# Optimization experiments

Measured on AMD Instinct MI355X. Metric: run time of the kernel, lower is better.

Reference implementation:

```python
"""Hybrid parallel-branch decoder trunk (Griffin-style gated merge of four causal token mixers).

Inputs:
  x          (BATCH, SEQ, D_MODEL) float32 residual stream
  norm_g     (DEPTH, D_MODEL)               pre-mixer RMSNorm gains
  w_in       (DEPTH, D_MODEL, IN_COLS)      single combined input projection (all branches + merge gates)
  pool_w     (DEPTH, N_GROUPS, GROUP_W, GROUP_W)  per-group linear map of the pooling mixer
  pool_scale (DEPTH, BRANCH_W)              per-channel scale of the pooling mixer
  conv_w     (DEPTH, CONV_K, BRANCH_W)      depthwise conv (width 31) of the Conformer module
  conv_b     (DEPTH, BRANCH_W)
  conv_ln_g, conv_ln_b (DEPTH, BRANCH_W)    channel LayerNorm after the depthwise conv
  sgu_ln_g, sgu_ln_b   (DEPTH, BRANCH_W)    LayerNorm on the gMLP v half
  sgu_w      (DEPTH, N_GROUPS, CHUNK, CHUNK) per-group causal position-mixing matrices
  sgu_b      (DEPTH, N_GROUPS, CHUNK)       per-position bias of the spatial gating unit
  sc_w       (DEPTH, SHORT_K, BRANCH_W)     depthwise width-3 short conv
  w_branch   (DEPTH, N_BRANCH, BRANCH_W, D_MODEL) per-branch projection to D_MODEL
  w_o        (DEPTH, D_MODEL, D_MODEL)      single output projection after the gated merge
  final_g    (D_MODEL,)                     final RMSNorm gain
Output: (BATCH, SEQ, D_MODEL)
"""
import jax, jax.numpy as jnp
from jax import lax

D_MODEL = 1024
BATCH = 32
SEQ = 2048
DEPTH = 2

N_BRANCH = 4
BRANCH_W = D_MODEL // 2
N_GROUPS = 4
GROUP_W = BRANCH_W // N_GROUPS
POOL_WINDOWS = (2, 4, 8, 16)
CONV_K = 31
SHORT_K = 3
CHUNK = 128
N_PIECES = 12
N_BRANCH_COLS = N_PIECES * BRANCH_W
IN_COLS = N_BRANCH_COLS + N_BRANCH * D_MODEL
RMS_EPS = 1e-6
LN_EPS = 1e-5


def rms_norm(x, g):
    xf = x.astype(jnp.float32)
    y = xf * lax.rsqrt(jnp.mean(xf * xf, axis=-1, keepdims=True) + RMS_EPS)
    return (y * g.astype(jnp.float32)).astype(x.dtype)


def layer_norm(x, g, b):
    xf = x.astype(jnp.float32)
    mu = jnp.mean(xf, axis=-1, keepdims=True)
    var = jnp.mean(jnp.square(xf - mu), axis=-1, keepdims=True)
    y = (xf - mu) * lax.rsqrt(var + LN_EPS)
    return (y * g.astype(jnp.float32) + b.astype(jnp.float32)).astype(x.dtype)


def causal_dwconv(x, w):
    k, c = w.shape
    return lax.conv_general_dilated(
        x, w[:, None, :].astype(x.dtype), window_strides=(1,), padding=[(k - 1, 0)],
        dimension_numbers=("NWC", "WIO", "NWC"), feature_group_count=c)


def pool_mixer(xa, pool_w, pool_scale):
    b, s, _ = xa.shape
    xf = xa.astype(jnp.float32)
    csum = jnp.cumsum(xf, axis=1)
    t = jnp.arange(1, s + 1, dtype=jnp.float32)
    groups = []
    for j, win in enumerate(POOL_WINDOWS):
        cj = csum[..., j * GROUP_W:(j + 1) * GROUP_W]
        prev = jnp.pad(cj, ((0, 0), (win, 0), (0, 0)))[:, :s]
        mean = (cj - prev) / jnp.minimum(t, float(win))[None, :, None]
        groups.append(mean - xf[..., j * GROUP_W:(j + 1) * GROUP_W])
    pooled = jnp.stack(groups, axis=2)
    mixed = jnp.einsum("bsgc,gcd->bsgd", pooled, pool_w.astype(jnp.float32))
    return (mixed.reshape(b, s, BRANCH_W) * pool_scale.astype(jnp.float32)).astype(xa.dtype)


def conformer_conv(a, gb, conv_w, conv_b, ln_g, ln_b):
    y = a * jax.nn.sigmoid(gb)
    y = causal_dwconv(y, conv_w) + conv_b.astype(y.dtype)
    return jax.nn.silu(layer_norm(y, ln_g, ln_b))


def spatial_gating(u, v, ln_g, ln_b, sgu_w, sgu_b):
    b, s, _ = u.shape
    v = layer_norm(v, ln_g, ln_b).reshape(b, s // CHUNK, CHUNK, N_GROUPS, GROUP_W)
    mask = jnp.tril(jnp.ones((CHUNK, CHUNK), dtype=v.dtype))
    ws = sgu_w.astype(v.dtype) * mask[None]
    sp = jnp.einsum("gts,bnsgc->bntgc", ws, v) + sgu_b.T.astype(v.dtype)[None, None, :, :, None]
    return u * sp.reshape(b, s, BRANCH_W)


def short_gated_conv(bg, cg, xs, sc_w):
    return bg * causal_dwconv(cg * xs, sc_w)


def setup_inputs(seed: int = 0) -> dict:
    key = jax.random.key(seed)
    ks = jax.random.split(key, 20)
    f32 = jnp.float32
    nrm = lambda k, shape, scale: jax.random.normal(k, shape, f32) * scale
    return {
        "x": jax.random.normal(ks[0], (BATCH, SEQ, D_MODEL), f32),
        "norm_g": 1.0 + nrm(ks[1], (DEPTH, D_MODEL), 0.02),
        "w_in": nrm(ks[2], (DEPTH, D_MODEL, IN_COLS), D_MODEL ** -0.5),
        "pool_w": nrm(ks[3], (DEPTH, N_GROUPS, GROUP_W, GROUP_W), GROUP_W ** -0.5),
        "pool_scale": 1.0 + nrm(ks[4], (DEPTH, BRANCH_W), 0.02),
        "conv_w": nrm(ks[5], (DEPTH, CONV_K, BRANCH_W), CONV_K ** -0.5),
        "conv_b": nrm(ks[6], (DEPTH, BRANCH_W), 0.01),
        "conv_ln_g": 1.0 + nrm(ks[7], (DEPTH, BRANCH_W), 0.02),
        "conv_ln_b": nrm(ks[8], (DEPTH, BRANCH_W), 0.01),
        "sgu_ln_g": 1.0 + nrm(ks[9], (DEPTH, BRANCH_W), 0.02),
        "sgu_ln_b": nrm(ks[10], (DEPTH, BRANCH_W), 0.01),
        "sgu_w": nrm(ks[11], (DEPTH, N_GROUPS, CHUNK, CHUNK), CHUNK ** -0.5),
        "sgu_b": 1.0 + nrm(ks[12], (DEPTH, N_GROUPS, CHUNK), 0.01),
        "sc_w": nrm(ks[13], (DEPTH, SHORT_K, BRANCH_W), SHORT_K ** -0.5),
        "w_branch": nrm(ks[14], (DEPTH, N_BRANCH, BRANCH_W, D_MODEL), BRANCH_W ** -0.5),
        "w_o": nrm(ks[15], (DEPTH, D_MODEL, D_MODEL), D_MODEL ** -0.5),
        "final_g": 1.0 + nrm(ks[16], (D_MODEL,), 0.02),
    }


def reference(x, norm_g, w_in, pool_w, pool_scale, conv_w, conv_b, conv_ln_g, conv_ln_b,
              sgu_ln_g, sgu_ln_b, sgu_w, sgu_b, sc_w, w_branch, w_o, final_g):
    b, s, d = x.shape
    for l in range(DEPTH):
        h = rms_norm(x, norm_g[l])
        proj = jnp.einsum("bsd,dk->bsk", h, w_in[l].astype(h.dtype))
        (p_x, p_gate, c_a, c_b, c_gate, g_u, g_v, g_gate,
         s_b, s_c, s_x, s_gate) = jnp.split(proj[..., :N_BRANCH_COLS], N_PIECES, axis=-1)
        merge_gates = jax.nn.sigmoid(proj[..., N_BRANCH_COLS:].reshape(b, s, N_BRANCH, d))

        z_pool = pool_mixer(p_x, pool_w[l], pool_scale[l]) * jax.nn.silu(p_gate)
        z_conv = conformer_conv(c_a, c_b, conv_w[l], conv_b[l], conv_ln_g[l], conv_ln_b[l]) * jax.nn.silu(c_gate)
        z_sgu = spatial_gating(g_u, g_v, sgu_ln_g[l], sgu_ln_b[l], sgu_w[l], sgu_b[l]) * jax.nn.silu(g_gate)
        z_sc = short_gated_conv(s_b, s_c, s_x, sc_w[l]) * jax.nn.silu(s_gate)

        z = jnp.stack([z_pool, z_conv, z_sgu, z_sc], axis=2)
        branch_out = jnp.einsum("bsnc,ncd->bsnd", z, w_branch[l].astype(z.dtype))
        merged = jnp.sum(merge_gates * branch_out, axis=2)
        x = x + jnp.einsum("bsd,de->bse", merged, w_o[l].astype(merged.dtype))
    return rms_norm(x, final_g)
```

## Files before the change

kernel.hip:

```cpp
#include <hip/hip_runtime.h>
#include <hip/hip_cooperative_groups.h>
#include <cstdio>
namespace cg = cooperative_groups;

#ifndef MULTI_LAUNCH
#define MULTI_LAUNCH 0
#endif

#ifndef REP_N
#define REP_N 1
#endif
#ifndef REP_A
#define REP_A 1
#endif
#ifndef REP_B
#define REP_B 1
#endif
#ifndef REP_C
#define REP_C 1
#endif
#define REP_M0 1
#define REP_M1 1
#define REP_M2 1
#define REP_M3 1
#define LAS __attribute__((address_space(3)))
typedef unsigned short bf16_t;
typedef short bf16x8 __attribute__((ext_vector_type(8)));
typedef float f32x4 __attribute__((ext_vector_type(4)));
typedef float f32x2 __attribute__((ext_vector_type(2)));
typedef unsigned u32x4 __attribute__((ext_vector_type(4)));
typedef unsigned u32x2 __attribute__((ext_vector_type(2)));

constexpr int DM = 1024, SEQ = 2048, NTOK = 32 * 2048, DEPTH = 2, BWID = 512, INC = 10240, GATE0 = 6144;
constexpr int PP = 6144;
constexpr int NS = 1, TS = NTOK / NS;
constexpr int LDS_BYTES = 139264;
constexpr int VP = 1040;

struct Params {
    const float* in[17];
    float* out;
    unsigned char* ws;
    int ts, ns, ph_lo, ph_hi;
    unsigned long long o_win, o_wb, o_wo, o_pw, o_sw, o_h, o_z, o_bar, o_proj;
};

__device__ __forceinline__ int otid() { int t = threadIdx.x; asm volatile("" : "+v"(t)); return t; }
__device__ __forceinline__ unsigned cvt_pk_bf16(float lo, float hi) { unsigned r; asm volatile("v_cvt_pk_bf16_f32 %0, %1, %2" : "=v"(r) : "v"(lo), "v"(hi)); return r; }
__device__ __forceinline__ bf16_t f2bf(float f) { unsigned u = __float_as_uint(f); u += 0x7FFFu + ((u >> 16) & 1u); return (bf16_t)(u >> 16); }
__device__ __forceinline__ void unpack8(const u32x4 v, float (&f)[8]) {
    f[0] = __uint_as_float(v.x << 16); f[1] = __uint_as_float(v.x & 0xffff0000u); f[2] = __uint_as_float(v.y << 16); f[3] = __uint_as_float(v.y & 0xffff0000u);
    f[4] = __uint_as_float(v.z << 16); f[5] = __uint_as_float(v.z & 0xffff0000u); f[6] = __uint_as_float(v.w << 16); f[7] = __uint_as_float(v.w & 0xffff0000u);
}
__device__ __forceinline__ u32x4 pack8(const float (&f)[8]) { u32x4 r; r.x = cvt_pk_bf16(f[0], f[1]); r.y = cvt_pk_bf16(f[2], f[3]); r.z = cvt_pk_bf16(f[4], f[5]); r.w = cvt_pk_bf16(f[6], f[7]); return r; }
__device__ __forceinline__ void unpack4(const u32x2 v, float (&f)[4]) { f[0] = __uint_as_float(v.x << 16); f[1] = __uint_as_float(v.x & 0xffff0000u); f[2] = __uint_as_float(v.y << 16); f[3] = __uint_as_float(v.y & 0xffff0000u); }
__device__ __forceinline__ float sigm(float x) { return __builtin_amdgcn_rcpf(1.0f + __expf(-x)); }
__device__ __forceinline__ float silu(float x) { return x * sigm(x); }
__device__ __forceinline__ void load8f(const float* p, float (&f)[8]) { const f32x4 a = *(const f32x4*)p, b = *(const f32x4*)(p + 4); f[0] = a[0]; f[1] = a[1]; f[2] = a[2]; f[3] = a[3]; f[4] = b[0]; f[5] = b[1]; f[6] = b[2]; f[7] = b[3]; }
__device__ __forceinline__ float wave_sum(float v) {
#pragma unroll
    for (int o = 32; o >= 1; o >>= 1) v += __shfl_xor(v, o);
    return v;
}
__device__ __forceinline__ u32x2 tr_read(unsigned lds_addr) { u32x2 r; asm volatile("ds_read_b64_tr_b16 %0, %1\n\ts_waitcnt lgkmcnt(0)" : "=&v"(r) : "v"(lds_addr) : "memory"); return r; }

namespace pg8 {
constexpr int BM = 256, BK = 64, HALF = 128, HTB = HALF * BK * 2, STAGE_BYTES = 8 * HTB, NXCD = 8, WGM = 8;
__device__ __forceinline__ int lds_byte(int r, int c) { const int st = (r >> 4) * 2 + (c >> 5), rr = r & 15, cc = c & 31, ob = rr * 64 + cc * 2; return st * 1024 + (ob ^ (((ob >> 9) & 1) << 5)); }
__device__ __forceinline__ void stage_rc(int b, int& R, int& C) { const int st = b / 1024, sb = b % 1024, swz = sb ^ (((sb >> 9) & 1) << 5); R = (st >> 1) * 16 + swz / 64; C = (st & 1) * 32 + (swz % 64) / 2; }
__device__ __forceinline__ int perm32(int rho) { const int n = rho >> 4, i = rho & 15; return 8 * (i >> 2) + 4 * n + (i & 3); }

struct Unit { int pm, pn, br; };
struct Gemm { const bf16_t* A; const bf16_t* Bt; };

template <int NM, int NN, int NBR>
struct Order {
    int G, c;
    __device__ __forceinline__ bool next(int i, Unit& u) const {
        constexpr int nwg = NM * NN;
        const int ti = i / NBR;
        const long L = (long)ti * G + c; if (L >= nwg) return false;
        int wgid = (int)L; { constexpr int q = nwg / NXCD, r = nwg % NXCD; const int xcd = wgid % NXCD, off = wgid / NXCD; wgid = (xcd < r ? xcd * (q + 1) : r * (q + 1) + (xcd - r) * q) + off; }
        constexpr int nig = WGM * NN; const int gid = wgid / nig, fm = gid * WGM, gsz = (NM - fm) < WGM ? (NM - fm) : WGM;
        u.pm = fm + ((wgid % nig) % gsz); u.pn = (wgid % nig) / gsz; u.br = i % NBR; return true;
    }
    __device__ __forceinline__ void brow(const Unit& u, int& r0, int& r1) const { r0 = u.pn * BM; r1 = r0 + HALF; }
    __device__ __forceinline__ size_t aoff(const Unit&) const { return 0; }
};
struct OrderC : Order<TS / 256, DM / 256, 4> {
    __device__ __forceinline__ size_t aoff(const Unit& u) const { const int slot = (u.br == 0) ? 1 : (u.br == 1) ? 3 : (u.br == 2) ? 4 : 6; return (size_t)slot * TS * BWID * 2; }
};
struct OrderA : Order<TS / 256, INC / 256, 1> {
    __device__ __forceinline__ void brow(const Unit& u, int& r0, int& r1) const {
        const int pn = u.pn;
        if (pn < 8) { const int pc = pn >> 1; const int piece = (pc == 0) ? 0 : (pc == 1) ? 1 : (pc == 2) ? 4 : 6; r0 = piece * 512 + (pn & 1) * 256; r1 = r0 + HALF; }
        else if (pn < 24) { const int q = (pn - 8) >> 2, sub = (pn - 8) & 3; const int pa = (q == 0) ? 2 : (q == 1) ? 9 : (q == 2) ? 8 : 5, pb = (q == 0) ? 3 : (q == 1) ? 10 : (q == 2) ? 11 : 7;
            r0 = pa * 512 + HALF * sub; r1 = pb * 512 + HALF * sub; }
        else { r0 = pn * BM; r1 = r0 + HALF; }
    }
};

struct EpiProj {
    static constexpr bool PERM = true;
    static __device__ __forceinline__ bool zero_after(const Unit&) { return true; }
    bf16_t* O; bf16_t* G;
    __device__ __forceinline__ void operator()(f32x4 (&acc)[2][2][4][2], const Unit& u, int wr, int wc, int fr_, int fq) const {
        int fr = fr_; asm volatile("" : "+v"(fr));
        if (u.pn < 8) {
            const int pc = u.pn >> 1; const int slot = (pc == 0) ? 0 : (pc == 1) ? 1 : (pc == 2) ? 3 : 5;
            const int row0 = u.pm * BM + wr * 64 + fr, col0 = (u.pn & 1) * BM + wc * 32 + 8 * fq;
            bf16_t* Op = O + (size_t)slot * TS * BWID;
#pragma unroll
            for (int ai = 0; ai < 2; ++ai)
#pragma unroll
                for (int m = 0; m < 4; ++m) { bf16_t* rowp = Op + (size_t)(row0 + ai * HALF + m * 16) * BWID + col0;
#pragma unroll
                    for (int bj = 0; bj < 2; ++bj) { const f32x4 v0 = acc[ai][bj][m][0], v1 = acc[ai][bj][m][1];
                        u32x4 w; w.x = cvt_pk_bf16(v0[0], v0[1]); w.y = cvt_pk_bf16(v0[2], v0[3]); w.z = cvt_pk_bf16(v1[0], v1[1]); w.w = cvt_pk_bf16(v1[2], v1[3]);
                        __builtin_nontemporal_store(w, (u32x4*)(rowp + bj * HALF)); } }
        } else if (u.pn < GATE0 / BM) {
            const int q = (u.pn - 8) >> 2, sub = (u.pn - 8) & 3; const int slot = (q == 0) ? 2 : (q == 1) ? 7 : (q == 2) ? 6 : 4;
            const int row0 = u.pm * BM + wr * 64 + fr, col0 = sub * HALF + wc * 32 + 8 * fq;
            bf16_t* Op = O + (size_t)slot * TS * BWID;
#pragma unroll
            for (int ai = 0; ai < 2; ++ai)
#pragma unroll
                for (int m = 0; m < 4; ++m) {
                    float f[8];
#pragma unroll
                    for (int n = 0; n < 2; ++n)
#pragma unroll
                        for (int j = 0; j < 4; ++j) { const float av = acc[ai][0][m][n][j], bv = acc[ai][1][m][n][j];
                            const float sg = __builtin_amdgcn_rcpf(1.0f + __builtin_amdgcn_exp2f(bv));
                            f[n * 4 + j] = av * ((q == 1) ? bv : (q == 0) ? sg : bv * sg); }
                    __builtin_nontemporal_store(pack8(f), (u32x4*)(Op + (size_t)(row0 + ai * HALF + m * 16) * BWID + col0)); }
        } else {
            unsigned char* gb = (unsigned char*)G + ((size_t)u.pm * 16 + (u.pn - GATE0 / BM)) * 65536 + (((wr * 4 + wc) * 4 + fq) * 16 + fr) * 16;
#pragma unroll
            for (int ai = 0; ai < 2; ++ai)
#pragma unroll
                for (int m = 0; m < 4; ++m) {
                    u32x4 w;
#pragma unroll
                    for (int bj = 0; bj < 2; ++bj)
#pragma unroll
                        for (int n = 0; n < 2; ++n) { unsigned q = 0u;
#pragma unroll
                            for (int j = 0; j < 4; ++j) q = __builtin_amdgcn_cvt_pk_u8_f32(fmaxf(__builtin_amdgcn_rcpf(__builtin_fmaf(__builtin_amdgcn_exp2f(acc[ai][bj][m][n][j]), 1.0f / 255.0f, 1.0f / 255.0f)), 1.0f), j, q);
                            w[bj * 2 + n] = q; }
                    __builtin_nontemporal_store(w, (u32x4*)(gb + (ai * 4 + m) * 8192)); }
        }
    }
};
struct EpiGate {
    static constexpr bool PERM = true;
    static __device__ __forceinline__ bool zero_after(const Unit& u) { return u.br == 3; }
    const bf16_t* G; bf16_t* merged;
    __device__ __forceinline__ void operator()(f32x4 (&acc)[2][2][4][2], const Unit& u, int wr, int wc, int fr_, int fq) const {
        int fr = fr_; asm volatile("" : "+v"(fr));
        const int lrow0 = wr * 64 + fr, lcol0 = wc * 32 + 8 * fq;
        const int br = u.br;
        const bool lastb = (br == 3);
        const unsigned char* gp0 = (const unsigned char*)G + ((size_t)u.pm * 16 + br * 4 + u.pn) * 65536 + (((wr * 4 + wc) * 4 + fq) * 16 + fr) * 16;
        const unsigned char* gnp = lastb ? gp0 : gp0 + 4 * 65536;
        u32x4 gc[2][4], gn[2][4];
#pragma unroll
        for (int ai = 0; ai < 2; ++ai)
#pragma unroll
            for (int m = 0; m < 4; ++m) { gc[ai][m] = *(const u32x4*)(gp0 + (ai * 4 + m) * 8192); gn[ai][m] = (u32x4){0u, 0u, 0u, 0u}; if (!lastb) gn[ai][m] = *(const u32x4*)(gnp + (ai * 4 + m) * 8192); }
#pragma unroll
        for (int ai = 0; ai < 2; ++ai)
#pragma unroll
            for (int m = 0; m < 4; ++m)
#pragma unroll
                for (int bj = 0; bj < 2; ++bj) {
#pragma unroll
                    for (int n = 0; n < 2; ++n) {
                        const unsigned c = gc[ai][m][bj * 2 + n], d = gn[ai][m][bj * 2 + n];
                        float fc[4], fd[4];
                        fc[0] = (float)(c & 0xffu); fc[1] = (float)((c >> 8) & 0xffu); fc[2] = (float)((c >> 16) & 0xffu); fc[3] = (float)(c >> 24);
                        fd[0] = (float)(d & 0xffu); fd[1] = (float)((d >> 8) & 0xffu); fd[2] = (float)((d >> 16) & 0xffu); fd[3] = (float)(d >> 24);
#pragma unroll
                        for (int j = 0; j < 4; ++j) acc[ai][bj][m][n][j] *= fc[j] * (lastb ? (1.0f / 255.0f) : __builtin_amdgcn_rcpf(fd[j]));
                    }
                    if (lastb) { const f32x4 v0 = acc[ai][bj][m][0], v1 = acc[ai][bj][m][1];
                        u32x4 w; w.x = cvt_pk_bf16(v0[0], v0[1]); w.y = cvt_pk_bf16(v0[2], v0[3]); w.z = cvt_pk_bf16(v1[0], v1[1]); w.w = cvt_pk_bf16(v1[2], v1[3]);
                        *(u32x4*)(merged + ((size_t)u.pm * BM + lrow0 + ai * HALF + m * 16) * DM + u.pn * BM + lcol0 + bj * HALF) = w; }
                }
    }
};
struct EpiRes {
    static constexpr bool PERM = false;
    static __device__ __forceinline__ bool zero_after(const Unit&) { return true; }
    const float* res; float* C; int ldc;
    __device__ __forceinline__ void operator()(const f32x4 (&acc)[2][2][4][2], const Unit& u, int wr, int wc, int fr_, int fq) const {
        int fr = fr_; asm volatile("" : "+v"(fr));
        const int row0 = u.pm * BM + wr * 64 + fr, col0 = u.pn * BM + wc * 32 + 4 * fq;
#pragma unroll
        for (int ai = 0; ai < 2; ++ai)
#pragma unroll
            for (int m = 0; m < 4; ++m) { const size_t off = (size_t)(row0 + ai * HALF + m * 16) * ldc + col0;
                f32x4 rv[2][2];
#pragma unroll
                for (int bj = 0; bj < 2; ++bj)
#pragma unroll
                    for (int n = 0; n < 2; ++n) rv[bj][n] = *(const f32x4*)(res + off + bj * HALF + n * 16);
#pragma unroll
                for (int bj = 0; bj < 2; ++bj)
#pragma unroll
                    for (int n = 0; n < 2; ++n) *(f32x4*)(C + off + bj * HALF + n * 16) = acc[ai][bj][m][n] + rv[bj][n]; }
    }
};

template <int K, size_t B_BR, class Epi, class Sched>
__device__ __forceinline__ void gemm_phase(LAS unsigned char* lds, const Gemm g, const Sched& S, const Epi& E) {
    const int tid = otid(), wid = __builtin_amdgcn_readfirstlane(tid >> 6), lane = tid & 63, wr = wid >> 2, wc = wid & 3, fr = lane & 15, fq = lane >> 4;
    constexpr int nt = K / BK;
    unsigned voffA[2], voffB[2];
#pragma unroll
    for (int i = 0; i < 2; ++i) { int R, C; stage_rc(tid * 16 + i * 8192, R, C); const int Rb = Epi::PERM ? ((R & ~31) + perm32(R & 31)) : R;
        voffA[i] = (unsigned)(R * K + C) * 2u; voffB[i] = (unsigned)(Rb * K + C) * 2u; }
    constexpr size_t kstep = (size_t)(BK * 2);
    constexpr size_t hstep = (size_t)HALF * K * 2;
    constexpr size_t tstep = 2 * hstep;
    const unsigned ldsw = (unsigned)wid * 1024u;
    const int aoff = lds_byte(wr * 64 + fr, fq * 8), boff = lds_byte(wc * 32 + fr, fq * 8);
#define PG8_SA(b, h) (((b) * 2 + (h)) * HTB)
#define PG8_SB(b, h) ((4 + (b) * 2 + (h)) * HTB)
#define PG8_STAGE(bufoff, gbase, voff) do { _Pragma("unroll") for (int _i = 0; _i < 2; ++_i) \
        __builtin_amdgcn_global_load_lds((const unsigned*)((const char*)(gbase) + (voff)[_i]), (LAS unsigned*)(lds + (bufoff) + ldsw + _i * 8192), 16, 0, 0); } while (0)
#define PG8_LDA(dst, b, h) do { _Pragma("unroll") for (int m = 0; m < 4; ++m) _Pragma("unroll") for (int k = 0; k < 2; ++k) dst[m][k] = *(const LAS bf16x8*)(lds + PG8_SA(b, h) + aoff + m * 2048 + k * 1024); } while (0)
#define PG8_LDB(dst, b, h) do { _Pragma("unroll") for (int n = 0; n < 2; ++n) _Pragma("unroll") for (int k = 0; k < 2; ++k) dst[n][k] = *(const LAS bf16x8*)(lds + PG8_SB(b, h) + boff + n * 2048 + k * 1024); } while (0)
#define PG8_MMA(ai, bj, At, Bt) do { __builtin_amdgcn_s_setprio(1); _Pragma("unroll") for (int m = 0; m < 4; ++m) _Pragma("unroll") for (int n = 0; n < 2; ++n) _Pragma("unroll") for (int k = 0; k < 2; ++k) \
        acc[ai][bj][m][n] = __builtin_amdgcn_mfma_f32_16x16x32_bf16(Bt[n][k], At[m][k], acc[ai][bj][m][n], 0, 0, 0); __builtin_amdgcn_s_setprio(0); } while (0)
#define PG8_WAIT_V(n) asm volatile("s_waitcnt vmcnt(" #n ")" ::: "memory")
#define PG8_WAIT_L(n) asm volatile("s_waitcnt lgkmcnt(" #n ")" ::: "memory")
#define PG8_BAR __builtin_amdgcn_s_barrier()
#define PG8_SCHED __builtin_amdgcn_sched_barrier(0)
    Unit cur, nxt; int ui = 0;
    if (!S.next(0, cur)) return;
    f32x4 acc[2][2][4][2];
#pragma unroll
    for (int a = 0; a < 2; ++a)
#pragma unroll
        for (int b = 0; b < 2; ++b)
#pragma unroll
            for (int m = 0; m < 4; ++m)
#pragma unroll
                for (int n = 0; n < 2; ++n) acc[a][b][m][n] = (f32x4){0.f, 0.f, 0.f, 0.f};
    bf16x8 At[4][2], B0[2][2], B1[2][2];
    const char* cA = (const char*)g.A + (size_t)cur.pm * tstep + S.aoff(cur); int rb0, rb1; S.brow(cur, rb0, rb1);
    const char* cB = (const char*)g.Bt + (size_t)rb0 * (K * 2) + (size_t)cur.br * B_BR; const char* cBh = (const char*)g.Bt + (size_t)rb1 * (K * 2) + (size_t)cur.br * B_BR;
    PG8_STAGE(PG8_SB(0, 0), cB, voffB); PG8_STAGE(PG8_SA(0, 0), cA, voffA); PG8_STAGE(PG8_SB(0, 1), cBh, voffB); PG8_STAGE(PG8_SA(0, 1), cA + hstep, voffA);
    if (wr == 1) PG8_BAR;
    PG8_WAIT_V(4); PG8_BAR;
    PG8_STAGE(PG8_SB(1, 0), cB + kstep, voffB); PG8_STAGE(PG8_SA(1, 0), cA + kstep, voffA); PG8_STAGE(PG8_SB(1, 1), cBh + kstep, voffB);
    PG8_WAIT_V(6); PG8_BAR;
    for (;;) {
        const bool has_next = S.next(ui + 1, nxt);
        const char* nA = has_next ? (const char*)g.A + (size_t)nxt.pm * tstep + S.aoff(nxt) : cA; int rn0 = 0, rn1 = 0; if (has_next) S.brow(nxt, rn0, rn1);
        const char* nB = has_next ? (const char*)g.Bt + (size_t)rn0 * (K * 2) + (size_t)nxt.br * B_BR : cB; const char* nBh = has_next ? (const char*)g.Bt + (size_t)rn1 * (K * 2) + (size_t)nxt.br * B_BR : cBh;
        for (int t = 0; t < nt; t += 2) {
            const bool last = (t == nt - 2);
            const char* a1 = cA + (size_t)(t + 1) * kstep;
            const char* a2 = last ? nA : cA + (size_t)(t + 2) * kstep; const char* b2 = last ? nB : cB + (size_t)(t + 2) * kstep; const char* b2h = last ? nBh : cBh + (size_t)(t + 2) * kstep;
            const char* a3 = a2 + kstep; const char* b3 = b2 + kstep; const char* b3h = b2h + kstep;
            PG8_LDB(B0, 0, 0); PG8_SCHED; PG8_LDA(At, 0, 0); PG8_STAGE(PG8_SA(1, 1), a1 + hstep, voffA);
            PG8_WAIT_L(8); PG8_BAR; PG8_WAIT_L(0); PG8_MMA(0, 0, At, B0); PG8_BAR; PG8_SCHED;
            PG8_LDB(B1, 0, 1); PG8_STAGE(PG8_SB(0, 0), b2, voffB);
            PG8_BAR; PG8_WAIT_L(0); PG8_MMA(0, 1, At, B1); PG8_BAR;
            PG8_LDA(At, 0, 1); PG8_STAGE(PG8_SA(0, 0), a2, voffA);
            PG8_BAR; PG8_WAIT_L(0); PG8_MMA(1, 0, At, B0); PG8_BAR; PG8_SCHED;
            PG8_STAGE(PG8_SB(0, 1), b2h, voffB);
            PG8_WAIT_V(6); PG8_BAR; PG8_MMA(1, 1, At, B1); PG8_BAR;
            PG8_LDB(B0, 1, 0); PG8_SCHED; PG8_LDA(At, 1, 0); PG8_STAGE(PG8_SA(0, 1), a2 + hstep, voffA);
            PG8_WAIT_L(8); PG8_BAR; PG8_WAIT_L(0); PG8_MMA(0, 0, At, B0); PG8_BAR; PG8_SCHED;
            PG8_LDB(B1, 1, 1); PG8_STAGE(PG8_SB(1, 0), b3, voffB);
            PG8_BAR; PG8_WAIT_L(0); PG8_MMA(0, 1, At, B1); PG8_BAR;
            PG8_LDA(At, 1, 1); PG8_STAGE(PG8_SA(1, 0), a3, voffA);
            PG8_BAR; PG8_WAIT_L(0); PG8_MMA(1, 0, At, B0); PG8_BAR; PG8_SCHED;
            PG8_STAGE(PG8_SB(1, 1), b3h, voffB);
            PG8_WAIT_V(6); PG8_BAR; PG8_MMA(1, 1, At, B1); PG8_BAR;
        }
        E(acc, cur, wr, wc, fr, fq);
        if (!has_next) break;
        if (Epi::zero_after(cur))
#pragma unroll
        for (int a = 0; a < 2; ++a)
#pragma unroll
            for (int b = 0; b < 2; ++b)
#pragma unroll
                for (int m = 0; m < 4; ++m)
#pragma unroll
                    for (int n = 0; n < 2; ++n) acc[a][b][m][n] = (f32x4){0.f, 0.f, 0.f, 0.f};
        cur = nxt; cA = nA; cB = nB; cBh = nBh; ++ui;
    }
    PG8_WAIT_V(0);
    if (wr == 0) PG8_BAR;
    PG8_BAR;
#undef PG8_SA
#undef PG8_SB
#undef PG8_STAGE
#undef PG8_LDA
#undef PG8_LDB
#undef PG8_MMA
#undef PG8_WAIT_V
#undef PG8_WAIT_L
#undef PG8_BAR
#undef PG8_SCHED
}
}

__device__ void phase_norm_bf16(const float* __restrict__ xin, const float* __restrict__ g, bf16_t* __restrict__ h, int rows);
struct TJob { const float* src; bf16_t* dst; int R, C, tr, tc; float scale; };
__device__ __forceinline__ TJob prep_job(const Params& p, int i) {
    bf16_t* win = (bf16_t*)(p.ws + p.o_win); bf16_t* wb = (bf16_t*)(p.ws + p.o_wb); bf16_t* wo = (bf16_t*)(p.ws + p.o_wo); bf16_t* pw = (bf16_t*)(p.ws + p.o_pw);
    constexpr int T_WIN = 16 * 160, T_WB = 8 * 16, T_WO = 16 * 16, T_PW = 4;
    constexpr int N0 = DEPTH * T_WIN, N1 = N0 + 8 * T_WB, N2 = N1 + DEPTH * T_WO;
    TJob j; j.scale = 1.0f;
    if (i < N0) { const int l = i / T_WIN, t = i % T_WIN; j.src = p.in[2] + (size_t)l * DM * INC; j.dst = win + (size_t)l * DM * INC; j.R = DM; j.C = INC; j.tr = t / 160; j.tc = t % 160;
        const int piece = j.tc >> 3; j.scale = (piece >= 12 || piece == 3 || piece == 7 || piece == 11) ? -1.4426950408889634f : (piece == 5 || piece == 8) ? -0.6931471805599453f : 1.0f; }
    else if (i < N1) { const int k = i - N0, m = k / T_WB, t = k % T_WB; j.src = p.in[14] + (size_t)m * BWID * DM; j.dst = wb + (size_t)m * BWID * DM; j.R = BWID; j.C = DM; j.tr = t / 16; j.tc = t % 16; }
    else if (i < N2) { const int k = i - N1, l = k / T_WO, t = k % T_WO; j.src = p.in[15] + (size_t)l * DM * DM; j.dst = wo + (size_t)l * DM * DM; j.R = DM; j.C = DM; j.tr = t / 16; j.tc = t % 16; }
    else { const int k = i - N2, m = k / T_PW, t = k % T_PW; j.src = p.in[3] + (size_t)m * 128 * 128; j.dst = pw + (size_t)m * 128 * 128; j.R = 128; j.C = 128; j.tr = t / 2; j.tc = t % 2; }
    return j;
}
__device__ void phase_prep(const Params& p, LAS unsigned char* lds) {
    LAS float* sm = (LAS float*)lds;
    const int tid = otid();
    constexpr int NT = DEPTH * 16 * 160 + 8 * 8 * 16 + DEPTH * 16 * 16 + 8 * 4;
    const int lr = tid >> 4, lc = (tid & 15) * 4;
    f32x4 v0, v1;
    int i = blockIdx.x;
    if (i < NT) { const TJob j = prep_job(p, i); const float* sp = j.src + (size_t)(j.tr * 64 + lr) * j.C + j.tc * 64 + lc; v0 = *(const f32x4*)sp; v1 = *(const f32x4*)(sp + (size_t)32 * j.C); }
    for (; i < NT; i += gridDim.x) {
        const TJob j = prep_job(p, i);
#pragma unroll
        for (int e = 0; e < 4; ++e) { sm[lr * 65 + lc + e] = v0[e]; sm[(lr + 32) * 65 + lc + e] = v1[e]; }
        __syncthreads();
        const int in = i + gridDim.x;
        if (in < NT) { const TJob jn = prep_job(p, in); const float* sp = jn.src + (size_t)(jn.tr * 64 + lr) * jn.C + jn.tc * 64 + lc; v0 = *(const f32x4*)sp; v1 = *(const f32x4*)(sp + (size_t)32 * jn.C); }
        { const int c = tid >> 3, r8 = (tid & 7) * 8; float o[8];
#pragma unroll
          for (int e = 0; e < 8; ++e) o[e] = sm[(r8 + e) * 65 + c] * j.scale;
          *(u32x4*)(j.dst + (size_t)(j.tc * 64 + c) * j.R + j.tr * 64 + r8) = pack8(o); }
        __syncthreads();
    }
    const float* sgw = p.in[11]; bf16_t* sw = (bf16_t*)(p.ws + p.o_sw);
    for (int k = blockIdx.x * 512 + tid; k < DEPTH * 4 * 128 * 128; k += gridDim.x * 512) { const int s_ = k & 127, t = (k >> 7) & 127; sw[k] = (s_ <= t) ? f2bf(sgw[k]) : (bf16_t)0; }
    phase_norm_bf16(p.in[0], p.in[1], (bf16_t*)(p.ws + p.o_h), NTOK);
}

__device__ void phase_norm_bf16(const float* __restrict__ xin, const float* __restrict__ g, bf16_t* __restrict__ h, int rows) {
    const int tid = otid(), lane = tid & 63, w = tid >> 6;
    float gv[2][8];
    load8f(g + 8 * lane, gv[0]); load8f(g + 512 + 8 * lane, gv[1]);
    for (int row = blockIdx.x * 8 + w; row < rows; row += gridDim.x * 8) {
        const float* xr = xin + (size_t)row * DM + 8 * lane;
        float v[2][8]; load8f(xr, v[0]); load8f(xr + 512, v[1]);
        float ss = 0.f;
#pragma unroll
        for (int i = 0; i < 2; ++i)
#pragma unroll
            for (int j = 0; j < 8; ++j) ss += v[i][j] * v[i][j];
        ss = wave_sum(ss);
        const float r = rsqrtf(ss * (1.0f / 1024.0f) + 1e-6f);
#pragma unroll
        for (int i = 0; i < 2; ++i) { float o[8];
#pragma unroll
            for (int j = 0; j < 8; ++j) o[j] = v[i][j] * r * gv[i][j];
            *(u32x4*)(h + (size_t)row * DM + 512 * i + 8 * lane) = pack8(o); }
    }
}
__device__ void phase_norm_final(float* __restrict__ x, const float* __restrict__ g, int rows) {
    const int tid = otid(), lane = tid & 63, w = tid >> 6;
    float gv[2][8];
    load8f(g + 8 * lane, gv[0]); load8f(g + 512 + 8 * lane, gv[1]);
    for (int row = blockIdx.x * 8 + w; row < rows; row += gridDim.x * 8) {
        float* xr = x + (size_t)row * DM + 8 * lane;
        float v[2][8]; load8f(xr, v[0]); load8f(xr + 512, v[1]);
        float ss = 0.f;
#pragma unroll
        for (int i = 0; i < 2; ++i)
#pragma unroll
            for (int j = 0; j < 8; ++j) ss += v[i][j] * v[i][j];
        ss = wave_sum(ss);
        const float r = rsqrtf(ss * (1.0f / 1024.0f) + 1e-6f);
#pragma unroll
        for (int i = 0; i < 2; ++i) {
            f32x4 a, b;
#pragma unroll
            for (int j = 0; j < 4; ++j) { a[j] = v[i][j] * r * gv[i][j]; b[j] = v[i][4 + j] * r * gv[i][4 + j]; }
            *(f32x4*)(xr + 512 * i) = a; *(f32x4*)(xr + 512 * i + 4) = b; }
    }
}

#define PO(k) ((size_t)(k) * TS * BWID)
__device__ void mix_sc(const Params& p, int l, const bf16_t* proj, bf16_t* z3, int r0, int pos0) {
    const int tid = otid(), lane = tid & 63, w = tid >> 6, c0 = lane * 8;
    const float* scw = p.in[13] + (size_t)l * 3 * BWID + c0;
    float w0[8], w1[8], w2[8]; load8f(scw, w0); load8f(scw + BWID, w1); load8f(scw + 2 * BWID, w2);
    const int r = r0 + 16 * w, pos = pos0 + 16 * w;
    const bf16_t* bgp = proj + PO(6) + c0; const bf16_t* cxp = proj + PO(7) + c0;
    u32x4 vb[16], vc[18];
    vc[0] = (u32x4){0u, 0u, 0u, 0u}; vc[1] = vc[0];
    if (pos > 0) { vc[0] = *(const u32x4*)(cxp + (size_t)(r - 2) * BWID); vc[1] = *(const u32x4*)(cxp + (size_t)(r - 1) * BWID); }
#pragma unroll
    for (int jj = 0; jj < 16; ++jj) { vb[jj] = *(const u32x4*)(bgp + (size_t)(r + jj) * BWID); vc[2 + jj] = *(const u32x4*)(cxp + (size_t)(r + jj) * BWID); }
    float p2[8], p1[8];
    unpack8(vc[0], p2); unpack8(vc[1], p1);
#pragma unroll
    for (int jj = 0; jj < 16; ++jj) {
        float b[8], cur[8], o[8]; unpack8(vb[jj], b); unpack8(vc[2 + jj], cur);
#pragma unroll
        for (int j = 0; j < 8; ++j) { o[j] = b[j] * (w0[j] * p2[j] + w1[j] * p1[j] + w2[j] * cur[j]); p2[j] = p1[j]; p1[j] = cur[j]; }
        *(u32x4*)(z3 + (size_t)(r + jj) * BWID + c0) = pack8(o);
    }
}

__device__ void mix_conv(const Params& p, int l, const bf16_t* proj, bf16_t* z1, int r0, int pos0, LAS unsigned char* lds) {
    const int tid = otid(), lane = tid & 63, w = tid >> 6, c0 = lane * 8;
    LAS unsigned char* Y = lds; LAS unsigned char* W = lds + 94 * VP;
    const float* cw = p.in[5] + (size_t)l * 31 * BWID;
    float bias[8], lng[8], lnb[8];
    load8f(p.in[6] + (size_t)l * BWID + c0, bias); load8f(p.in[7] + (size_t)l * BWID + c0, lng); load8f(p.in[8] + (size_t)l * BWID + c0, lnb);
    u32x4 la[12];
#define CONV_LOAD(q) do { _Pragma("unroll") for (int i = 0; i < 12; ++i) { const int row = 12 * w + i; const bool valid = (row < 94) && (pos0 + 64 * (q) - 30 + row >= 0); \
        la[i] = (u32x4){0u, 0u, 0u, 0u}; if (valid) la[i] = *(const u32x4*)(proj + (size_t)(r0 + 64 * (q) - 30 + row) * BWID + PO(2) + c0); } } while (0)
    CONV_LOAD(0);
    for (int i = tid; i < 31 * 64; i += 512) { const int k = i >> 6, cgp = i & 63; float f[8]; load8f(cw + k * BWID + cgp * 8, f); *(LAS u32x4*)(W + k * 1024 + cgp * 16) = pack8(f); }
#pragma unroll
    for (int q = 0; q < 2; ++q) {
        const int tr = r0 + 64 * q;
        __syncthreads();
#pragma unroll
        for (int i = 0; i < 12; ++i) { const int row = 12 * w + i; if (row < 94) *(LAS u32x4*)(Y + row * VP + lane * 16) = la[i]; }
        __syncthreads();
        if (q == 0) CONV_LOAD(1);
        u32x4 gtv[8];
#pragma unroll
        for (int j = 0; j < 8; ++j) gtv[j] = *(const u32x4*)(proj + (size_t)(tr + 8 * w + j) * BWID + PO(3) + c0);
        float acc[8][8];
#pragma unroll
        for (int j = 0; j < 8; ++j)
#pragma unroll
            for (int c = 0; c < 8; ++c) acc[j][c] = bias[c];
#pragma unroll 1
        for (int k = 0; k < 31; ++k) {
            float wv[8]; unpack8(*(const LAS u32x4*)(W + k * 1024 + lane * 16), wv);
#pragma unroll
            for (int j = 0; j < 8; ++j) { float yv[8]; unpack8(*(const LAS u32x4*)(Y + (8 * w + j + k) * VP + lane * 16), yv);
#pragma unroll
                for (int c = 0; c < 8; ++c) acc[j][c] += wv[c] * yv[c]; }
        }
#pragma unroll
        for (int j = 0; j < 8; ++j) {
            float s = 0.f, ss = 0.f;
#pragma unroll
            for (int c = 0; c < 8; ++c) { s += acc[j][c]; ss += acc[j][c] * acc[j][c]; }
            s = wave_sum(s); ss = wave_sum(ss);
            const float mean = s * (1.0f / 512.0f); const float var = fmaxf(ss * (1.0f / 512.0f) - mean * mean, 0.f); const float rstd = rsqrtf(var + 1e-5f);
            const int row = tr + 8 * w + j;
            float gt[8], o[8]; unpack8(gtv[j], gt);
#pragma unroll
            for (int c = 0; c < 8; ++c) { const float v = (acc[j][c] - mean) * rstd * lng[c] + lnb[c]; o[c] = silu(v) * silu(gt[c]); }
            *(u32x4*)(z1 + (size_t)row * BWID + c0) = pack8(o);
        }
    }
}

#undef CONV_LOAD
__device__ __forceinline__ u32x4 sel4(bool c, const u32x4 a, const u32x4 b) { u32x4 r; r.x = c ? a.x : b.x; r.y = c ? a.y : b.y; r.z = c ? a.z : b.z; r.w = c ? a.w : b.w; return r; }

__device__ void mix_pool(const Params& p, int l, const bf16_t* proj, bf16_t* z0, int r0, int pos0, LAS unsigned char* lds) {
    const int tid = otid(), lane = tid & 63, w = tid >> 6, c0 = lane * 8;
    LAS unsigned char* P = lds;
    {
        const int g4 = lane >> 4, win = 2 << g4;
        const int r = r0 + 16 * w, pos = pos0 + 16 * w;
        u32x4 R[32];
#pragma unroll
        for (int i = 0; i < 16; ++i) { R[i] = (u32x4){0u, 0u, 0u, 0u}; if (pos > 0) R[i] = *(const u32x4*)(proj + (size_t)(r - 16 + i) * BWID + c0); }
#pragma unroll
        for (int i = 0; i < 16; ++i) R[16 + i] = *(const u32x4*)(proj + (size_t)(r + i) * BWID + c0);
        float S[8];
#pragma unroll
        for (int j = 0; j < 8; ++j) S[j] = 0.f;
#pragma unroll
        for (int i = 1; i <= 16; ++i) { float x[8]; unpack8(R[16 - i], x); const float mk = (i <= win) ? 1.0f : 0.0f;
#pragma unroll
            for (int j = 0; j < 8; ++j) S[j] += mk * x[j]; }
#pragma unroll
        for (int jj = 0; jj < 16; ++jj) {
            const int ps = pos + jj; float xv[8], xo[8], o[8];
            unpack8(R[16 + jj], xv);
            const u32x4 ro = sel4(g4 < 2, sel4(g4 == 0, R[16 + jj - 2], R[16 + jj - 4]), sel4(g4 == 2, R[16 + jj - 8], R[jj]));
            unpack8(ro, xo);
            const int cnt = (ps + 1 < win) ? ps + 1 : win; const float inv = 1.0f / (float)cnt;
#pragma unroll
            for (int j = 0; j < 8; ++j) { S[j] += xv[j] - xo[j]; o[j] = S[j] * inv - xv[j]; }
            *(LAS u32x4*)(P + (16 * w + jj) * VP + lane * 16) = pack8(o);
        }
    }
    __syncthreads();
    {
        const int g = w >> 1, fr = lane & 15, fq = lane >> 4;
        const bf16_t* pwT = (const bf16_t*)(p.ws + p.o_pw) + (size_t)(l * 4 + g) * 128 * 128;
        u32x2 gtv[8][4];
#pragma unroll
        for (int tt = 0; tt < 8; ++tt)
#pragma unroll
            for (int dt = 0; dt < 4; ++dt) gtv[tt][dt] = *(const u32x2*)(proj + (size_t)(r0 + 16 * tt + fr) * BWID + PO(1) + 64 * w + 16 * dt + 4 * fq);
        bf16x8 A[4][4];
#pragma unroll
        for (int dt = 0; dt < 4; ++dt)
#pragma unroll
            for (int kk = 0; kk < 4; ++kk) A[dt][kk] = *(const bf16x8*)(pwT + (size_t)(64 * (w & 1) + 16 * dt + fr) * 128 + 32 * kk + 8 * fq);
        const float* psc = p.in[4] + (size_t)l * BWID;
        f32x4 sc[4];
#pragma unroll
        for (int dt = 0; dt < 4; ++dt) sc[dt] = *(const f32x4*)(psc + 64 * w + 16 * dt + 4 * fq);
#pragma unroll
        for (int tt = 0; tt < 8; ++tt) {
            bf16x8 Bf[4];
#pragma unroll
            for (int kk = 0; kk < 4; ++kk) Bf[kk] = *(const LAS bf16x8*)(P + (16 * tt + fr) * VP + (128 * g + 32 * kk + 8 * fq) * 2);
            f32x4 acc[4];
#pragma unroll
            for (int dt = 0; dt < 4; ++dt) { acc[dt] = (f32x4){0.f, 0.f, 0.f, 0.f};
#pragma unroll
                for (int kk = 0; kk < 4; ++kk) acc[dt] = __builtin_amdgcn_mfma_f32_16x16x32_bf16(A[dt][kk], Bf[kk], acc[dt], 0, 0, 0); }
            const int row = r0 + 16 * tt + fr;
#pragma unroll
            for (int dt = 0; dt < 4; ++dt) { const int d = 64 * w + 16 * dt + 4 * fq;
                float gt[4]; unpack4(gtv[tt][dt], gt);
                u32x2 o; o.x = cvt_pk_bf16(acc[dt][0] * sc[dt][0] * silu(gt[0]), acc[dt][1] * sc[dt][1] * silu(gt[1])); o.y = cvt_pk_bf16(acc[dt][2] * sc[dt][2] * silu(gt[2]), acc[dt][3] * sc[dt][3] * silu(gt[3]));
                *(u32x2*)(z0 + (size_t)row * BWID + d) = o; }
        }
    }
}

__device__ void mix_sgu(const Params& p, int l, const bf16_t* proj, bf16_t* z2, int r0, LAS unsigned char* lds) {
    const int tid = otid(), lane = tid & 63, w = tid >> 6, c0 = lane * 8;
    LAS unsigned char* V = lds;
    {
        float lng[8], lnb[8]; load8f(p.in[9] + (size_t)l * BWID + c0, lng); load8f(p.in[10] + (size_t)l * BWID + c0, lnb);
        u32x4 R[16];
#pragma unroll
        for (int jj = 0; jj < 16; ++jj) R[jj] = *(const u32x4*)(proj + (size_t)(r0 + 16 * w + jj) * BWID + PO(5) + c0);
#pragma unroll
        for (int jj = 0; jj < 16; ++jj) {
            float x[8], o[8]; unpack8(R[jj], x);
            float s = 0.f, ss = 0.f;
#pragma unroll
            for (int c = 0; c < 8; ++c) { s += x[c]; ss += x[c] * x[c]; }
            s = wave_sum(s); ss = wave_sum(ss);
            const float mean = s * (1.0f / 512.0f); const float var = fmaxf(ss * (1.0f / 512.0f) - mean * mean, 0.f); const float rstd = rsqrtf(var + 1e-5f);
#pragma unroll
            for (int c = 0; c < 8; ++c) o[c] = (x[c] - mean) * rstd * lng[c] + lnb[c];
            *(LAS u32x4*)(V + (16 * w + jj) * VP + lane * 16) = pack8(o);
        }
    }
    __syncthreads();
    {
        const int g = w >> 1, fr = lane & 15, fq = lane >> 4;
        const unsigned vbase = (unsigned)(size_t)V;
        bf16x8 A[4][4];
#pragma unroll
        for (int ct = 0; ct < 4; ++ct)
#pragma unroll
            for (int kk = 0; kk < 4; ++kk) {
                const unsigned a = vbase + (unsigned)((32 * kk + 8 * fq + (fr >> 2)) * VP + (64 * w + 16 * ct + 4 * (fr & 3)) * 2);
                const u32x2 lo = tr_read(a), hi = tr_read(a + 4 * VP);
                u32x4 t; t.x = lo.x; t.y = lo.y; t.z = hi.x; t.w = hi.y;
                A[ct][kk] = __builtin_bit_cast(bf16x8, t);
            }
        const bf16_t* swm = (const bf16_t*)(p.ws + p.o_sw) + (size_t)(l * 4 + g) * 128 * 128;
        const float* sb = p.in[12] + (size_t)(l * 4 + g) * 128;
#pragma unroll
        for (int hb = 0; hb < 2; ++hb) {
            u32x2 uu[4][4]; bf16x8 Wf[4][4]; float bias[4];
#pragma unroll
            for (int t4 = 0; t4 < 4; ++t4) { const int tt = hb * 4 + t4; const bf16_t* pr = proj + (size_t)(r0 + 16 * tt + fr) * BWID + 64 * w + 4 * fq;
#pragma unroll
                for (int ct = 0; ct < 4; ++ct) uu[t4][ct] = *(const u32x2*)(pr + PO(4) + 16 * ct);
#pragma unroll
                for (int kk = 0; kk < 4; ++kk) if (kk < (tt >> 1) + 1) Wf[t4][kk] = *(const bf16x8*)(swm + (size_t)(16 * tt + fr) * 128 + 32 * kk + 8 * fq);
                bias[t4] = sb[16 * tt + fr]; }
#pragma unroll
            for (int t4 = 0; t4 < 4; ++t4) { const int tt = hb * 4 + t4;
                f32x4 acc[4];
#pragma unroll
                for (int ct = 0; ct < 4; ++ct) acc[ct] = (f32x4){0.f, 0.f, 0.f, 0.f};
#pragma unroll
                for (int kk = 0; kk < 4; ++kk) if (kk < (tt >> 1) + 1) {
#pragma unroll
                    for (int ct = 0; ct < 4; ++ct) acc[ct] = __builtin_amdgcn_mfma_f32_16x16x32_bf16(A[ct][kk], Wf[t4][kk], acc[ct], 0, 0, 0); }
                const int row = r0 + 16 * tt + fr;
#pragma unroll
                for (int ct = 0; ct < 4; ++ct) { const int c = 64 * w + 16 * ct + 4 * fq;
                    float u[4]; unpack4(uu[t4][ct], u);
                    u32x2 o; o.x = cvt_pk_bf16(u[0] * (acc[ct][0] + bias[t4]), u[1] * (acc[ct][1] + bias[t4])); o.y = cvt_pk_bf16(u[2] * (acc[ct][2] + bias[t4]), u[3] * (acc[ct][3] + bias[t4]));
                    *(u32x2*)(z2 + (size_t)row * BWID + c) = o; }
            }
        }
    }
}

__device__ void phase_mix(const Params& p, int l, const bf16_t* proj, bf16_t* z, LAS unsigned char* lds) {
    constexpr int nchunk = TS / 128;
    for (int i = blockIdx.x; i < 4 * nchunk; i += gridDim.x) {
        const int j = i % nchunk, br = ((i / nchunk) + j) & 3, r0 = j * 128, pos0 = (j & 15) * 128;
        if (br == 0) for (int rr = 0; rr < REP_M0; ++rr) { mix_pool(p, l, proj, z + PO(1), r0, pos0, lds); __syncthreads(); }
        else if (br == 1) for (int rr = 0; rr < REP_M1; ++rr) { mix_conv(p, l, proj, z + PO(3), r0, pos0, lds); __syncthreads(); }
        else if (br == 2) for (int rr = 0; rr < REP_M2; ++rr) { mix_sgu(p, l, proj, z + PO(4), r0, lds); __syncthreads(); }
        else for (int rr = 0; rr < REP_M3; ++rr) { mix_sc(p, l, proj, z + PO(6), r0, pos0); __syncthreads(); }
    }
}

#define XB_TMO      128
#define XB_XCNT(j)  (256  + 64 * (j))
#define XB_XSUB(j)  (1280 + 64 * (j))
#define XB_XGEN(j)  (2304 + 64 * (j))
#define XB_TOP      3328
#define XB_TOPGEN   3392
#define XCD_BAR_WORDS 3456
#define XB_SPIN_CAP (1u << 20)
__device__ __forceinline__ unsigned xb_ld(unsigned* p)              { return __hip_atomic_load(p, __ATOMIC_RELAXED, __HIP_MEMORY_SCOPE_AGENT); }
__device__ __forceinline__ unsigned xb_add(unsigned* p, unsigned v) { return __hip_atomic_fetch_add(p, v, __ATOMIC_RELAXED, __HIP_MEMORY_SCOPE_AGENT); }
__device__ __forceinline__ unsigned xb_xcc_id() { return (unsigned)__builtin_amdgcn_s_getreg((3 << 11) | 20) & 0xFu; }
#define XB_SPIN(cond, bar) do { unsigned _sp = 0; while (cond) { __builtin_amdgcn_s_sleep(1); \
    if ((++_sp & 255u) == 0u) { if (xb_ld(&(bar)[XB_TMO])) break; if (_sp > XB_SPIN_CAP) { atomicAdd(&(bar)[XB_TMO], 1u); break; } } } } while (0)
struct XcdBarrier { unsigned* bar; unsigned x; volatile LAS unsigned* st; };
__device__ __forceinline__ XcdBarrier xcd_barrier_post(unsigned* bar, volatile LAS unsigned* st) {
    XcdBarrier b; b.bar = bar; b.x = xb_xcc_id(); b.st = st;
    if (threadIdx.x == 0) (void)xb_add(&bar[XB_XCNT(b.x)], 1u);
    return b;
}
__device__ __forceinline__ void xcd_barrier_complete(unsigned* bar, unsigned x, unsigned& nloc, unsigned& nx) {
    const unsigned G = gridDim.x * gridDim.y * gridDim.z;
    unsigned sum, cnt, mine, sp = 0u;
    for (;;) {
        sum = 0u; cnt = 0u; mine = 0u;
#pragma unroll
        for (unsigned j = 0; j < 16; ++j) { const unsigned c = xb_ld(&bar[XB_XCNT(j)]); sum += c; cnt += (c > 0u) ? 1u : 0u; mine = (j == x) ? c : mine; }
        if (sum == G) break;
        __builtin_amdgcn_s_sleep(1);
        if ((++sp & 255u) == 0u) { if (xb_ld(&bar[XB_TMO])) break; if (sp > XB_SPIN_CAP) { atomicAdd(&bar[XB_TMO], 1u); break; } }
    }
    nloc = mine > 0u ? mine : 1u; nx = cnt > 0u ? cnt : 1u;
}
__device__ __forceinline__ void xcd_barrier(const XcdBarrier& b) {
    asm volatile("s_waitcnt vmcnt(0)" ::: "memory");
    __syncthreads();
    if (threadIdx.x == 0) {
        unsigned* bar = b.bar;
        __builtin_amdgcn_s_waitcnt(0);
        unsigned nloc = b.st[0], nx = b.st[1];
        if (nloc == 0u) { xcd_barrier_complete(bar, b.x, nloc, nx); b.st[0] = nloc; b.st[1] = nx; }
        const unsigned old = xb_add(&bar[XB_XSUB(b.x)], 1u);
        const unsigned gen = old / nloc;
        if (old + 1u == (gen + 1u) * nloc) {
            __builtin_amdgcn_fence(__ATOMIC_RELEASE, "agent");
            asm volatile("s_waitcnt vmcnt(0)" ::: "memory");
            const unsigned og = xb_add(&bar[XB_TOP], 1u);
            const unsigned tg = og / nx;
            if (og + 1u == (tg + 1u) * nx) xb_add(&bar[XB_TOPGEN], 1u);
            else XB_SPIN(xb_ld(&bar[XB_TOPGEN]) == tg, bar);
            __builtin_amdgcn_fence(__ATOMIC_ACQUIRE, "agent");
            xb_add(&bar[XB_XGEN(b.x)], 1u);
            asm volatile("s_waitcnt vmcnt(0)" ::: "memory");
        } else {
            XB_SPIN(xb_ld(&bar[XB_XGEN(b.x)]) == gen, bar);
            __builtin_amdgcn_fence(__ATOMIC_ACQUIRE, "agent");
            asm volatile("s_waitcnt vmcnt(0)" ::: "memory");
        }
    }
    __syncthreads();
}

__global__ void __launch_bounds__(512) mk_forward(Params p) {
    extern __shared__ __attribute__((aligned(16))) unsigned char lds_raw[];
    LAS unsigned char* lds = (LAS unsigned char*)lds_raw;
    cg::grid_group grid = cg::this_grid();
    volatile LAS unsigned* stw = (volatile LAS unsigned*)(lds + LDS_BYTES - 16);
    if (threadIdx.x == 0) { stw[0] = 0u; stw[1] = 0u; }
    __syncthreads();
    const XcdBarrier xbar = xcd_barrier_post((unsigned*)(p.ws + p.o_bar), stw);
    int ph = 0;
#define PHASE_ON (ph >= p.ph_lo && ph < p.ph_hi)
#ifndef XSYNC
#define XSYNC 0
#endif
#define PHASE_END do { if (PHASE_ON && ph + 1 < p.ph_hi) { if (p.ph_hi > 100000) grid.sync();   xcd_barrier(xbar); for (int xs = 0; xs < XSYNC; ++xs) xcd_barrier(xbar); } ++ph; } while (0)
    constexpr int ts = TS;
    bf16_t* win = (bf16_t*)(p.ws + p.o_win); bf16_t* wb = (bf16_t*)(p.ws + p.o_wb); bf16_t* wo = (bf16_t*)(p.ws + p.o_wo);
    bf16_t* h0 = (bf16_t*)(p.ws + p.o_h); bf16_t* proj = (bf16_t*)(p.ws + p.o_proj);

    if (PHASE_ON) phase_prep(p, lds);
    PHASE_END;
#pragma unroll 1
    for (int l = 0; l < DEPTH; ++l) {
        const float* xin = (l == 0) ? p.in[0] : p.out;
#pragma unroll 1
        for (int s = 0; s < NS; ++s) {
            const size_t tok0 = (size_t)s * ts;
            bf16_t* h = h0 + tok0 * DM; bf16_t* merged = h;
            if (l > 0) { if (PHASE_ON) phase_norm_bf16(xin + tok0 * DM, p.in[1] + (size_t)l * DM, h, ts);
                PHASE_END; }
            if (PHASE_ON) for (int rep = 0; rep < REP_A; ++rep) { pg8::Gemm g{h, win + (size_t)l * DM * INC}; pg8::OrderA S; S.G = (int)gridDim.x; S.c = (int)blockIdx.x; pg8::EpiProj E{proj, proj + (size_t)8 * TS * BWID}; pg8::gemm_phase<DM, 0>(lds, g, S, E); }
            PHASE_END;
            if (PHASE_ON) phase_mix(p, l, proj, proj, lds);
            PHASE_END;
            if (PHASE_ON) for (int rep = 0; rep < REP_C; ++rep) { pg8::Gemm g{proj, wb + (size_t)l * 4 * BWID * DM}; pg8::OrderC S; S.G = (int)gridDim.x; S.c = (int)blockIdx.x;
                pg8::EpiGate E{proj + (size_t)8 * TS * BWID, merged}; pg8::gemm_phase<BWID, (size_t)BWID * DM * 2>(lds, g, S, E); }
            PHASE_END;
            if (PHASE_ON) { pg8::Gemm g{merged, wo + (size_t)l * DM * DM}; pg8::Order<TS / 256, DM / 256, 1> S{(int)gridDim.x, (int)blockIdx.x};
                pg8::EpiRes E{xin + tok0 * DM, p.out + tok0 * DM, DM}; pg8::gemm_phase<DM, 0>(lds, g, S, E); }
            PHASE_END;
        }
    }
    if (PHASE_ON) phase_norm_final(p.out, p.in[16], NTOK);
    PHASE_END;
}

extern "C" void kernel_launch(void* const* d_in, const int* in_sizes, int n_in, void* d_out, int out_size, void* d_ws, size_t ws_size, hipStream_t stream) {
    static int grid = 0;
    if (grid == 0) {
        int dev = 0, cus = 0, per_cu = 0;
        hipGetDevice(&dev); hipDeviceGetAttribute(&cus, hipDeviceAttributeMultiprocessorCount, dev);
        if (hipFuncSetAttribute((const void*)mk_forward, hipFuncAttributeMaxDynamicSharedMemorySize, LDS_BYTES) != hipSuccess) { fprintf(stderr, "hipFuncSetAttribute failed\n"); grid = -1; return; }
        if (hipOccupancyMaxActiveBlocksPerMultiprocessor(&per_cu, (const void*)mk_forward, 512, LDS_BYTES) != hipSuccess || per_cu < 1) { fprintf(stderr, "occupancy query: %d\n", per_cu); per_cu = 1; }
        (void)hipGetLastError();
        grid = cus * per_cu;
    }
    if (grid < 0) return;
    Params p{};
    for (int i = 0; i < 17; ++i) p.in[i] = (const float*)d_in[i];
    p.out = (float*)d_out; p.ws = (unsigned char*)d_ws;
    p.ns = NS; p.ts = TS;
    size_t o = 0;
    p.o_win = o; o += (size_t)DEPTH * DM * INC * 2;
    p.o_wb = o; o += (size_t)DEPTH * 4 * BWID * DM * 2;
    p.o_wo = o; o += (size_t)DEPTH * DM * DM * 2;
    p.o_pw = o; o += (size_t)DEPTH * 4 * 128 * 128 * 2;
    p.o_sw = o; o += (size_t)DEPTH * 4 * 128 * 128 * 2;
    p.o_bar = o; o += 16384;
    p.o_h = o; o += (size_t)NTOK * DM * 2;
    p.o_z = 0;
    p.o_proj = o; o += (size_t)p.ts * (8 * BWID * 2 + 4096);
    if (o > ws_size) { fprintf(stderr, "kernel_launch: workspace too small: need %zu, have %zu\n", o, ws_size); return; }
    const int nph = 1 + NS * 4 + (DEPTH - 1) * NS * 5 + 1;
    if (hipMemsetAsync((char*)d_ws + p.o_bar, 0, 16384, stream) != hipSuccess) { fprintf(stderr, "kernel_launch: memset failed\n"); return; }
#if MULTI_LAUNCH
    for (int ph = 0; ph < nph; ++ph) { p.ph_lo = ph; p.ph_hi = ph + 1; hipLaunchKernelGGL(mk_forward, dim3(grid), dim3(512), LDS_BYTES, stream, p); }
#else
    p.ph_lo = 0; p.ph_hi = nph;
    void* args[] = {&p};
    hipError_t e = hipLaunchCooperativeKernel((const void*)mk_forward, dim3(grid), dim3(512), args, LDS_BYTES, stream);
    if (e != hipSuccess) fprintf(stderr, "cooperative launch failed: %s (grid %d)\n", hipGetErrorString(e), grid);
#endif
}
```

Before: 4.531 ms.

## Compute merge-gate projection with FP8 MFMA GEMM and split from branch projection

Splits the merge-gate columns (4096 of the 10240 input-projection columns) out of the bf16 input GEMM. They now run in a separate FP8 GEMM using the scaled 16x16x128 f8f6f4 MFMA, with fp8 copies of the normed activations and gate weights, and the weights pre-scaled by 32 to keep them in range. The goal is to roughly halve the cost of the gate GEMM and its operand traffic, at the price of lower gate precision and the extra fp8 buffers. It also drops the multi-launch and phase-range machinery, uses mbcnt/bpermute for lane and wave ops, and moves small parameters into a workspace block.

```diff
diff --git a/kernel.hip b/kernel.hip
--- a/kernel.hip
+++ b/kernel.hip
@@ -30,6 +30,9 @@
 typedef float f32x2 __attribute__((ext_vector_type(2)));
 typedef unsigned u32x4 __attribute__((ext_vector_type(4)));
 typedef unsigned u32x2 __attribute__((ext_vector_type(2)));
+typedef int i32x8 __attribute__((ext_vector_type(8)));
+typedef int i32x4 __attribute__((ext_vector_type(4)));
+constexpr int WINR = 6144;
 
 constexpr int DM = 1024, SEQ = 2048, NTOK = 32 * 2048, DEPTH = 2, BWID = 512, INC = 10240, GATE0 = 6144;
 constexpr int PP = 6144;
@@ -37,15 +40,18 @@
 constexpr int LDS_BYTES = 139264;
 constexpr int VP = 1040;
 
+constexpr int SM1 = 0, SM4 = 2048, SM5 = 3072, SM6 = 34816, SM7 = 35840, SM8 = 36864, SM9 = 37888, SM10 = 38912, SM12 = 39936, SM13 = 40960, SM16 = 44032, SM_TOTAL = 45056;
+#define SMALLP(p, OFF) ((const float*)((p).ws + (p).o_small) + (OFF))
 struct Params {
     const float* in[17];
     float* out;
     unsigned char* ws;
-    int ts, ns, ph_lo, ph_hi;
-    unsigned long long o_win, o_wb, o_wo, o_pw, o_sw, o_h, o_z, o_bar, o_proj;
+    int ph_hi;
+    unsigned o_win, o_wb, o_wo, o_pw, o_sw, o_h, o_bar, o_proj, o_h8, o_wg8, o_small;
 };
 
-__device__ __forceinline__ int otid() { int t = threadIdx.x; asm volatile("" : "+v"(t)); return t; }
+__device__ __forceinline__ int lane_id() { return (int)__builtin_amdgcn_mbcnt_hi(~0u, __builtin_amdgcn_mbcnt_lo(~0u, 0u)); }
+__device__ __forceinline__ int otid(int wid0) { int t; asm volatile("v_mbcnt_lo_u32_b32 %0, -1, 0\n\tv_mbcnt_hi_u32_b32 %0, -1, %0" : "=v"(t)); return (wid0 << 6) | t; }
 __device__ __forceinline__ unsigned cvt_pk_bf16(float lo, float hi) { unsigned r; asm volatile("v_cvt_pk_bf16_f32 %0, %1, %2" : "=v"(r) : "v"(lo), "v"(hi)); return r; }
 __device__ __forceinline__ bf16_t f2bf(float f) { unsigned u = __float_as_uint(f); u += 0x7FFFu + ((u >> 16) & 1u); return (bf16_t)(u >> 16); }
 __device__ __forceinline__ void unpack8(const u32x4 v, float (&f)[8]) {
@@ -57,9 +63,10 @@
 __device__ __forceinline__ float sigm(float x) { return __builtin_amdgcn_rcpf(1.0f + __expf(-x)); }
 __device__ __forceinline__ float silu(float x) { return x * sigm(x); }
 __device__ __forceinline__ void load8f(const float* p, float (&f)[8]) { const f32x4 a = *(const f32x4*)p, b = *(const f32x4*)(p + 4); f[0] = a[0]; f[1] = a[1]; f[2] = a[2]; f[3] = a[3]; f[4] = b[0]; f[5] = b[1]; f[6] = b[2]; f[7] = b[3]; }
-__device__ __forceinline__ float wave_sum(float v) {
-#pragma unroll
-    for (int o = 32; o >= 1; o >>= 1) v += __shfl_xor(v, o);
+__device__ __forceinline__ float wave_sum(int wid0, float v) {
+    const int lane = otid(wid0) & 63;
+#pragma unroll
+    for (int o = 32; o >= 1; o >>= 1) v += __builtin_bit_cast(float, __builtin_amdgcn_ds_bpermute((lane ^ o) << 2, __builtin_bit_cast(int, v)));
     return v;
 }
 __device__ __forceinline__ u32x2 tr_read(unsigned lds_addr) { u32x2 r; asm volatile("ds_read_b64_tr_b16 %0, %1\n\ts_waitcnt lgkmcnt(0)" : "=&v"(r) : "v"(lds_addr) : "memory"); return r; }
@@ -90,7 +97,7 @@
 struct OrderC : Order<TS / 256, DM / 256, 4> {
     __device__ __forceinline__ size_t aoff(const Unit& u) const { const int slot = (u.br == 0) ? 1 : (u.br == 1) ? 3 : (u.br == 2) ? 4 : 6; return (size_t)slot * TS * BWID * 2; }
 };
-struct OrderA : Order<TS / 256, INC / 256, 1> {
+struct OrderA : Order<TS / 256, WINR / 256, 1> {
     __device__ __forceinline__ void brow(const Unit& u, int& r0, int& r1) const {
         const int pn = u.pn;
         if (pn < 8) { const int pc = pn >> 1; const int piece = (pc == 0) ? 0 : (pc == 1) ? 1 : (pc == 2) ? 4 : 6; r0 = piece * 512 + (pn & 1) * 256; r1 = r0 + HALF; }
@@ -103,7 +110,7 @@
 struct EpiProj {
     static constexpr bool PERM = true;
     static __device__ __forceinline__ bool zero_after(const Unit&) { return true; }
-    bf16_t* O; bf16_t* G;
+    bf16_t* O;
     __device__ __forceinline__ void operator()(f32x4 (&acc)[2][2][4][2], const Unit& u, int wr, int wc, int fr_, int fq) const {
         int fr = fr_; asm volatile("" : "+v"(fr));
         if (u.pn < 8) {
@@ -118,7 +125,7 @@
                     for (int bj = 0; bj < 2; ++bj) { const f32x4 v0 = acc[ai][bj][m][0], v1 = acc[ai][bj][m][1];
                         u32x4 w; w.x = cvt_pk_bf16(v0[0], v0[1]); w.y = cvt_pk_bf16(v0[2], v0[3]); w.z = cvt_pk_bf16(v1[0], v1[1]); w.w = cvt_pk_bf16(v1[2], v1[3]);
                         __builtin_nontemporal_store(w, (u32x4*)(rowp + bj * HALF)); } }
-        } else if (u.pn < GATE0 / BM) {
+        } else {
             const int q = (u.pn - 8) >> 2, sub = (u.pn - 8) & 3; const int slot = (q == 0) ? 2 : (q == 1) ? 7 : (q == 2) ? 6 : 4;
             const int row0 = u.pm * BM + wr * 64 + fr, col0 = sub * HALF + wc * 32 + 8 * fq;
             bf16_t* Op = O + (size_t)slot * TS * BWID;
@@ -134,22 +141,31 @@
                             const float sg = __builtin_amdgcn_rcpf(1.0f + __builtin_amdgcn_exp2f(bv));
                             f[n * 4 + j] = av * ((q == 1) ? bv : (q == 0) ? sg : bv * sg); }
                     __builtin_nontemporal_store(pack8(f), (u32x4*)(Op + (size_t)(row0 + ai * HALF + m * 16) * BWID + col0)); }
-        } else {
-            unsigned char* gb = (unsigned char*)G + ((size_t)u.pm * 16 + (u.pn - GATE0 / BM)) * 65536 + (((wr * 4 + wc) * 4 + fq) * 16 + fr) * 16;
-#pragma unroll
-            for (int ai = 0; ai < 2; ++ai)
-#pragma unroll
-                for (int m = 0; m < 4; ++m) {
-                    u32x4 w;
-#pragma unroll
-                    for (int bj = 0; bj < 2; ++bj)
-#pragma unroll
-                        for (int n = 0; n < 2; ++n) { unsigned q = 0u;
-#pragma unroll
-                            for (int j = 0; j < 4; ++j) q = __builtin_amdgcn_cvt_pk_u8_f32(fmaxf(__builtin_amdgcn_rcpf(__builtin_fmaf(__builtin_amdgcn_exp2f(acc[ai][bj][m][n][j]), 1.0f / 255.0f, 1.0f / 255.0f)), 1.0f), j, q);
-                            w[bj * 2 + n] = q; }
-                    __builtin_nontemporal_store(w, (u32x4*)(gb + (ai * 4 + m) * 8192)); }
-        }
+        }
+    }
+};
+struct EpiGateStore {
+    static constexpr bool PERM = true;
+    static __device__ __forceinline__ bool zero_after(const Unit&) { return true; }
+    unsigned char* G;
+    __device__ __forceinline__ void operator()(f32x4 (&acc)[2][2][4][2], const Unit& u, int wr, int wc, int fr_, int fq) const {
+        int fr = fr_; asm volatile("" : "+v"(fr));
+        unsigned char* gb = G + ((size_t)u.pm * 16 + u.pn) * 65536 + (((wr * 4 + wc) * 4 + fq) * 16 + fr) * 16;
+        const float c255 = 1.0f / 255.0f;
+#pragma unroll
+        for (int ai = 0; ai < 2; ++ai)
+#pragma unroll
+            for (int m = 0; m < 4; ++m) {
+                u32x4 w;
+#pragma unroll
+                for (int bj = 0; bj < 2; ++bj)
+#pragma unroll
+                    for (int n = 0; n < 2; ++n) { unsigned q = 0u;
+#pragma unroll
+                        for (int j = 0; j < 4; ++j) q = __builtin_amdgcn_cvt_pk_u8_f32(fmaxf(__builtin_amdgcn_rcpf(__builtin_fmaf(__builtin_amdgcn_exp2f(acc[ai][bj][m][n][j] * 0.03125f), c255, c255)), 1.0f), j, q);
+                        w[bj * 2 + n] = q; }
+                __builtin_nontemporal_store(w, (u32x4*)(gb + (ai * 4 + m) * 8192));
+                __builtin_amdgcn_sched_barrier(0); }
     }
 };
 struct EpiGate {
@@ -213,8 +229,8 @@
 };
 
 template <int K, size_t B_BR, class Epi, class Sched>
-__device__ __forceinline__ void gemm_phase(LAS unsigned char* lds, const Gemm g, const Sched& S, const Epi& E) {
-    const int tid = otid(), wid = __builtin_amdgcn_readfirstlane(tid >> 6), lane = tid & 63, wr = wid >> 2, wc = wid & 3, fr = lane & 15, fq = lane >> 4;
+__device__ __forceinline__ void gemm_phase(int wid0, LAS unsigned char* lds, const Gemm g, const Sched& S, const Epi& E) {
+    const int tid = otid(wid0), wid = __builtin_amdgcn_readfirstlane(tid >> 6), lane = tid & 63, wr = wid >> 2, wc = wid & 3, fr = lane & 15, fq = lane >> 4;
     constexpr int nt = K / BK;
     unsigned voffA[2], voffB[2];
 #pragma unroll
@@ -309,25 +325,128 @@
 #undef PG8_BAR
 #undef PG8_SCHED
 }
-}
-
-__device__ void phase_norm_bf16(const float* __restrict__ xin, const float* __restrict__ g, bf16_t* __restrict__ h, int rows);
-struct TJob { const float* src; bf16_t* dst; int R, C, tr, tc; float scale; };
+template <int RB, class Epi, class Sched>
+__device__ __forceinline__ void gemm_phase_f8(int wid0, LAS unsigned char* lds, const Gemm g, const Sched& S, const Epi& E) {
+    const int tid = otid(wid0), wid = __builtin_amdgcn_readfirstlane(tid >> 6), lane = tid & 63, wr = wid >> 2, wc = wid & 3, fr = lane & 15, fq = lane >> 4;
+    constexpr int nt = RB / 128;
+    constexpr int K = RB / 2;
+    constexpr size_t B_BR = 0;
+    unsigned voffA[2], voffB[2]; int aoff, boff;
+    constexpr size_t kstep = (size_t)(BK * 2);
+    constexpr size_t hstep = (size_t)HALF * K * 2;
+    constexpr size_t tstep = 2 * hstep;
+    const unsigned ldsw = (unsigned)wid * 1024u;
+#define PG8_SETUP() do { const int t_ = otid(wid0), l_ = t_ & 63, fr_ = l_ & 15, fq_ = l_ >> 4; \
+        _Pragma("unroll") for (int i = 0; i < 2; ++i) { int R, C; stage_rc(t_ * 16 + i * 8192, R, C); const int Rb = Epi::PERM ? ((R & ~31) + perm32(R & 31)) : R; \
+            voffA[i] = (unsigned)(R * K + C) * 2u; voffB[i] = (unsigned)(Rb * K + C) * 2u; } \
+        aoff = lds_byte(wr * 64 + fr_, fq_ * 16); boff = lds_byte(wc * 32 + fr_, fq_ * 16); } while (0)
+    PG8_SETUP();
+#define PG8_SA(b, h) (((b) * 2 + (h)) * HTB)
+#define PG8_SB(b, h) ((4 + (b) * 2 + (h)) * HTB)
+#define PG8_STAGE(bufoff, gbase, voff) do { _Pragma("unroll") for (int _i = 0; _i < 2; ++_i) \
+        __builtin_amdgcn_global_load_lds((const unsigned*)((const char*)(gbase) + (voff)[_i]), (LAS unsigned*)(lds + (bufoff) + ldsw + _i * 8192), 16, 0, 0); } while (0)
+#define PG8_LDA(dst, b, h) do { _Pragma("unroll") for (int m = 0; m < 4; ++m) dst[m] = *(const LAS i32x8*)(lds + PG8_SA(b, h) + aoff + m * 2048); } while (0)
+#define PG8_LDB(dst, b, h) do { _Pragma("unroll") for (int n = 0; n < 2; ++n) dst[n] = *(const LAS i32x8*)(lds + PG8_SB(b, h) + boff + n * 2048); } while (0)
+#define PG8_MMA(ai, bj, At, Bt) do { __builtin_amdgcn_s_setprio(1); _Pragma("unroll") for (int m = 0; m < 4; ++m) _Pragma("unroll") for (int n = 0; n < 2; ++n) \
+        acc[ai][bj][m][n] = __builtin_amdgcn_mfma_scale_f32_16x16x128_f8f6f4(Bt[n], At[m], acc[ai][bj][m][n], 0, 0, 0, 127, 0, 127); __builtin_amdgcn_s_setprio(0); } while (0)
+#define PG8_WAIT_V(n) asm volatile("s_waitcnt vmcnt(" #n ")" ::: "memory")
+#define PG8_WAIT_L(n) asm volatile("s_waitcnt lgkmcnt(" #n ")" ::: "memory")
+#define PG8_BAR __builtin_amdgcn_s_barrier()
+#define PG8_SCHED __builtin_amdgcn_sched_barrier(0)
+    Unit cur, nxt; int ui = 0;
+    if (!S.next(0, cur)) return;
+    f32x4 acc[2][2][4][2];
+#pragma unroll
+    for (int a = 0; a < 2; ++a)
+#pragma unroll
+        for (int b = 0; b < 2; ++b)
+#pragma unroll
+            for (int m = 0; m < 4; ++m)
+#pragma unroll
+                for (int n = 0; n < 2; ++n) acc[a][b][m][n] = (f32x4){0.f, 0.f, 0.f, 0.f};
+    i32x8 At[4], B0[2], B1[2];
+    const char* cA = (const char*)g.A + (size_t)cur.pm * tstep + S.aoff(cur); int rb0, rb1; S.brow(cur, rb0, rb1);
+    const char* cB = (const char*)g.Bt + (size_t)rb0 * (K * 2) + (size_t)cur.br * B_BR; const char* cBh = (const char*)g.Bt + (size_t)rb1 * (K * 2) + (size_t)cur.br * B_BR;
+    PG8_STAGE(PG8_SB(0, 0), cB, voffB); PG8_STAGE(PG8_SA(0, 0), cA, voffA); PG8_STAGE(PG8_SB(0, 1), cBh, voffB); PG8_STAGE(PG8_SA(0, 1), cA + hstep, voffA);
+    if (wr == 1) PG8_BAR;
+    PG8_WAIT_V(4); PG8_BAR;
+    PG8_STAGE(PG8_SB(1, 0), cB + kstep, voffB); PG8_STAGE(PG8_SA(1, 0), cA + kstep, voffA); PG8_STAGE(PG8_SB(1, 1), cBh + kstep, voffB);
+    PG8_WAIT_V(6); PG8_BAR;
+    for (;;) {
+        const bool has_next = S.next(ui + 1, nxt);
+        const char* nA = has_next ? (const char*)g.A + (size_t)nxt.pm * tstep + S.aoff(nxt) : cA; int rn0 = 0, rn1 = 0; if (has_next) S.brow(nxt, rn0, rn1);
+        const char* nB = has_next ? (const char*)g.Bt + (size_t)rn0 * (K * 2) + (size_t)nxt.br * B_BR : cB; const char* nBh = has_next ? (const char*)g.Bt + (size_t)rn1 * (K * 2) + (size_t)nxt.br * B_BR : cBh;
+        for (int t = 0; t < nt; t += 2) {
+            const bool last = (t == nt - 2);
+            const char* a1 = cA + (size_t)(t + 1) * kstep;
+            const char* a2 = last ? nA : cA + (size_t)(t + 2) * kstep; const char* b2 = last ? nB : cB + (size_t)(t + 2) * kstep; const char* b2h = last ? nBh : cBh + (size_t)(t + 2) * kstep;
+            const char* a3 = a2 + kstep; const char* b3 = b2 + kstep; const char* b3h = b2h + kstep;
+            PG8_LDB(B0, 0, 0); PG8_SCHED; PG8_LDA(At, 0, 0); PG8_STAGE(PG8_SA(1, 1), a1 + hstep, voffA);
+            PG8_WAIT_L(8); PG8_BAR; PG8_WAIT_L(0); PG8_MMA(0, 0, At, B0); PG8_BAR; PG8_SCHED;
+            PG8_LDB(B1, 0, 1); PG8_STAGE(PG8_SB(0, 0), b2, voffB);
+            PG8_BAR; PG8_WAIT_L(0); PG8_MMA(0, 1, At, B1); PG8_BAR;
+            PG8_LDA(At, 0, 1); PG8_STAGE(PG8_SA(0, 0), a2, voffA);
+            PG8_BAR; PG8_WAIT_L(0); PG8_MMA(1, 0, At, B0); PG8_BAR; PG8_SCHED;
+            PG8_STAGE(PG8_SB(0, 1), b2h, voffB);
+            PG8_WAIT_V(6); PG8_BAR; PG8_MMA(1, 1, At, B1); PG8_BAR;
+            PG8_LDB(B0, 1, 0); PG8_SCHED; PG8_LDA(At, 1, 0); PG8_STAGE(PG8_SA(0, 1), a2 + hstep, voffA);
+            PG8_WAIT_L(8); PG8_BAR; PG8_WAIT_L(0); PG8_MMA(0, 0, At, B0); PG8_BAR; PG8_SCHED;
+            PG8_LDB(B1, 1, 1); PG8_STAGE(PG8_SB(1, 0), b3, voffB);
+            PG8_BAR; PG8_WAIT_L(0); PG8_MMA(0, 1, At, B1); PG8_BAR;
+            PG8_LDA(At, 1, 1); PG8_STAGE(PG8_SA(1, 0), a3, voffA);
+            PG8_BAR; PG8_WAIT_L(0); PG8_MMA(1, 0, At, B0); PG8_BAR; PG8_SCHED;
+            PG8_STAGE(PG8_SB(1, 1), b3h, voffB);
+            PG8_WAIT_V(6); PG8_BAR; PG8_MMA(1, 1, At, B1); PG8_BAR;
+        }
+        { const int t2_ = otid(wid0) & 63; E(acc, cur, wr, wc, t2_ & 15, t2_ >> 4); }
+        if (!has_next) break;
+        if (Epi::zero_after(cur))
+#pragma unroll
+        for (int a = 0; a < 2; ++a)
+#pragma unroll
+            for (int b = 0; b < 2; ++b)
+#pragma unroll
+                for (int m = 0; m < 4; ++m)
+#pragma unroll
+                    for (int n = 0; n < 2; ++n) acc[a][b][m][n] = (f32x4){0.f, 0.f, 0.f, 0.f};
+        cur = nxt; cA = nA; cB = nB; cBh = nBh; ++ui;
+        PG8_SETUP();
+    }
+    PG8_WAIT_V(0);
+    if (wr == 0) PG8_BAR;
+    PG8_BAR;
+#undef PG8_SETUP
+#undef PG8_SA
+#undef PG8_SB
+#undef PG8_STAGE
+#undef PG8_LDA
+#undef PG8_LDB
+#undef PG8_MMA
+#undef PG8_WAIT_V
+#undef PG8_WAIT_L
+#undef PG8_BAR
+#undef PG8_SCHED
+}
+}
+
+__device__ void phase_norm_bf16(int wid0, const float* __restrict__ xin, const float* __restrict__ g, bf16_t* __restrict__ h, unsigned char* __restrict__ h8, int rows);
+struct TJob { const float* src; bf16_t* dst; unsigned char* dst8; int R, C, tr, tc; float scale; };
 __device__ __forceinline__ TJob prep_job(const Params& p, int i) {
     bf16_t* win = (bf16_t*)(p.ws + p.o_win); bf16_t* wb = (bf16_t*)(p.ws + p.o_wb); bf16_t* wo = (bf16_t*)(p.ws + p.o_wo); bf16_t* pw = (bf16_t*)(p.ws + p.o_pw);
     constexpr int T_WIN = 16 * 160, T_WB = 8 * 16, T_WO = 16 * 16, T_PW = 4;
     constexpr int N0 = DEPTH * T_WIN, N1 = N0 + 8 * T_WB, N2 = N1 + DEPTH * T_WO;
-    TJob j; j.scale = 1.0f;
-    if (i < N0) { const int l = i / T_WIN, t = i % T_WIN; j.src = p.in[2] + (size_t)l * DM * INC; j.dst = win + (size_t)l * DM * INC; j.R = DM; j.C = INC; j.tr = t / 160; j.tc = t % 160;
-        const int piece = j.tc >> 3; j.scale = (piece >= 12 || piece == 3 || piece == 7 || piece == 11) ? -1.4426950408889634f : (piece == 5 || piece == 8) ? -0.6931471805599453f : 1.0f; }
+    TJob j; j.scale = 1.0f; j.dst8 = nullptr;
+    if (i < N0) { const int l = i / T_WIN, t = i % T_WIN; j.src = p.in[2] + (size_t)l * DM * INC; j.dst = win + (size_t)l * DM * WINR; j.R = DM; j.C = INC; j.tr = t / 160; j.tc = t % 160;
+        const int piece = j.tc >> 3; j.scale = (piece >= 12 || piece == 3 || piece == 7 || piece == 11) ? -1.4426950408889634f : (piece == 5 || piece == 8) ? -0.6931471805599453f : 1.0f;
+        if (piece >= 12) { j.dst = nullptr; j.dst8 = p.ws + p.o_wg8 + (size_t)l * 4096 * DM + (size_t)(j.tc - 96) * 64 * DM; j.scale *= 32.0f; } }
     else if (i < N1) { const int k = i - N0, m = k / T_WB, t = k % T_WB; j.src = p.in[14] + (size_t)m * BWID * DM; j.dst = wb + (size_t)m * BWID * DM; j.R = BWID; j.C = DM; j.tr = t / 16; j.tc = t % 16; }
     else if (i < N2) { const int k = i - N1, l = k / T_WO, t = k % T_WO; j.src = p.in[15] + (size_t)l * DM * DM; j.dst = wo + (size_t)l * DM * DM; j.R = DM; j.C = DM; j.tr = t / 16; j.tc = t % 16; }
     else { const int k = i - N2, m = k / T_PW, t = k % T_PW; j.src = p.in[3] + (size_t)m * 128 * 128; j.dst = pw + (size_t)m * 128 * 128; j.R = 128; j.C = 128; j.tr = t / 2; j.tc = t % 2; }
     return j;
 }
-__device__ void phase_prep(const Params& p, LAS unsigned char* lds) {
+__device__ void phase_prep(int wid0, const Params& p, LAS unsigned char* lds) {
     LAS float* sm = (LAS float*)lds;
-    const int tid = otid();
+    const int tid = otid(wid0);
     constexpr int NT = DEPTH * 16 * 160 + 8 * 8 * 16 + DEPTH * 16 * 16 + 8 * 4;
     const int lr = tid >> 4, lc = (tid & 15) * 4;
     f32x4 v0, v1;
@@ -343,16 +462,24 @@
         { const int c = tid >> 3, r8 = (tid & 7) * 8; float o[8];
 #pragma unroll
           for (int e = 0; e < 8; ++e) o[e] = sm[(r8 + e) * 65 + c] * j.scale;
-          *(u32x4*)(j.dst + (size_t)(j.tc * 64 + c) * j.R + j.tr * 64 + r8) = pack8(o); }
+          if (j.dst8) { unsigned w0 = 0u, w1 = 0u; w0 = __builtin_amdgcn_cvt_pk_fp8_f32(o[0], o[1], w0, false); w0 = __builtin_amdgcn_cvt_pk_fp8_f32(o[2], o[3], w0, true); w1 = __builtin_amdgcn_cvt_pk_fp8_f32(o[4], o[5], w1, false); w1 = __builtin_amdgcn_cvt_pk_fp8_f32(o[6], o[7], w1, true);
+              *(u32x2*)(j.dst8 + (size_t)c * DM + j.tr * 64 + r8) = (u32x2){w0, w1}; }
+          else *(u32x4*)(j.dst + (size_t)(j.tc * 64 + c) * j.R + j.tr * 64 + r8) = pack8(o); }
         __syncthreads();
     }
     const float* sgw = p.in[11]; bf16_t* sw = (bf16_t*)(p.ws + p.o_sw);
     for (int k = blockIdx.x * 512 + tid; k < DEPTH * 4 * 128 * 128; k += gridDim.x * 512) { const int s_ = k & 127, t = (k >> 7) & 127; sw[k] = (s_ <= t) ? f2bf(sgw[k]) : (bf16_t)0; }
-    phase_norm_bf16(p.in[0], p.in[1], (bf16_t*)(p.ws + p.o_h), NTOK);
-}
-
-__device__ void phase_norm_bf16(const float* __restrict__ xin, const float* __restrict__ g, bf16_t* __restrict__ h, int rows) {
-    const int tid = otid(), lane = tid & 63, w = tid >> 6;
+    {
+        float* sd = (float*)(p.ws + p.o_small); const int gt = blockIdx.x * 512 + tid, gs = gridDim.x * 512;
+#define CPY(K, OFF, N) for (int k = gt; k < (N); k += gs) sd[(OFF) + k] = p.in[K][k];
+        CPY(1, SM1, 2048) CPY(4, SM4, 1024) CPY(5, SM5, 31744) CPY(6, SM6, 1024) CPY(7, SM7, 1024) CPY(8, SM8, 1024) CPY(9, SM9, 1024) CPY(10, SM10, 1024) CPY(12, SM12, 1024) CPY(13, SM13, 3072) CPY(16, SM16, 1024)
+#undef CPY
+    }
+    phase_norm_bf16(wid0, p.in[0], p.in[1], (bf16_t*)(p.ws + p.o_h), p.ws + p.o_h8, NTOK);
+}
+
+__device__ void phase_norm_bf16(int wid0, const float* __restrict__ xin, const float* __restrict__ g, bf16_t* __restrict__ h, unsigned char* __restrict__ h8, int rows) {
+    const int tid = otid(wid0), lane = tid & 63, w = tid >> 6;
     float gv[2][8];
     load8f(g + 8 * lane, gv[0]); load8f(g + 512 + 8 * lane, gv[1]);
     for (int row = blockIdx.x * 8 + w; row < rows; row += gridDim.x * 8) {
@@ -363,17 +490,19 @@
         for (int i = 0; i < 2; ++i)
 #pragma unroll
             for (int j = 0; j < 8; ++j) ss += v[i][j] * v[i][j];
-        ss = wave_sum(ss);
+        ss = wave_sum(wid0, ss);
         const float r = rsqrtf(ss * (1.0f / 1024.0f) + 1e-6f);
 #pragma unroll
         for (int i = 0; i < 2; ++i) { float o[8];
 #pragma unroll
             for (int j = 0; j < 8; ++j) o[j] = v[i][j] * r * gv[i][j];
-            *(u32x4*)(h + (size_t)row * DM + 512 * i + 8 * lane) = pack8(o); }
-    }
-}
-__device__ void phase_norm_final(float* __restrict__ x, const float* __restrict__ g, int rows) {
-    const int tid = otid(), lane = tid & 63, w = tid >> 6;
+            *(u32x4*)(h + (size_t)row * DM + 512 * i + 8 * lane) = pack8(o);
+            unsigned w0 = 0u, w1 = 0u; w0 = __builtin_amdgcn_cvt_pk_fp8_f32(o[0], o[1], w0, false); w0 = __builtin_amdgcn_cvt_pk_fp8_f32(o[2], o[3], w0, true); w1 = __builtin_amdgcn_cvt_pk_fp8_f32(o[4], o[5], w1, false); w1 = __builtin_amdgcn_cvt_pk_fp8_f32(o[6], o[7], w1, true);
+            *(u32x2*)(h8 + (size_t)row * DM + 512 * i + 8 * lane) = (u32x2){w0, w1}; }
+    }
+}
+__device__ void phase_norm_final(int wid0, float* __restrict__ x, const float* __restrict__ g, int rows) {
+    const int tid = otid(wid0), lane = tid & 63, w = tid >> 6;
     float gv[2][8];
     load8f(g + 8 * lane, gv[0]); load8f(g + 512 + 8 * lane, gv[1]);
     for (int row = blockIdx.x * 8 + w; row < rows; row += gridDim.x * 8) {
@@ -384,7 +513,7 @@
         for (int i = 0; i < 2; ++i)
 #pragma unroll
             for (int j = 0; j < 8; ++j) ss += v[i][j] * v[i][j];
-        ss = wave_sum(ss);
+        ss = wave_sum(wid0, ss);
         const float r = rsqrtf(ss * (1.0f / 1024.0f) + 1e-6f);
 #pragma unroll
         for (int i = 0; i < 2; ++i) {
@@ -396,9 +525,9 @@
 }
 
 #define PO(k) ((size_t)(k) * TS * BWID)
-__device__ void mix_sc(const Params& p, int l, const bf16_t* proj, bf16_t* z3, int r0, int pos0) {
-    const int tid = otid(), lane = tid & 63, w = tid >> 6, c0 = lane * 8;
-    const float* scw = p.in[13] + (size_t)l * 3 * BWID + c0;
+__device__ void mix_sc(int wid0, const Params& p, int l, const bf16_t* proj, bf16_t* z3, int r0, int pos0) {
+    const int tid = otid(wid0), lane = tid & 63, w = tid >> 6, c0 = lane * 8;
+    const float* scw = SMALLP(p, SM13) + (size_t)l * 3 * BWID + c0;
     float w0[8], w1[8], w2[8]; load8f(scw, w0); load8f(scw + BWID, w1); load8f(scw + 2 * BWID, w2);
     const int r = r0 + 16 * w, pos = pos0 + 16 * w;
     const bf16_t* bgp = proj + PO(6) + c0; const bf16_t* cxp = proj + PO(7) + c0;
@@ -418,12 +547,12 @@
     }
 }
 
-__device__ void mix_conv(const Params& p, int l, const bf16_t* proj, bf16_t* z1, int r0, int pos0, LAS unsigned char* lds) {
-    const int tid = otid(), lane = tid & 63, w = tid >> 6, c0 = lane * 8;
+__device__ void mix_conv(int wid0, const Params& p, int l, const bf16_t* proj, bf16_t* z1, int r0, int pos0, LAS unsigned char* lds) {
+    const int tid = otid(wid0), lane = tid & 63, w = tid >> 6, c0 = lane * 8;
     LAS unsigned char* Y = lds; LAS unsigned char* W = lds + 94 * VP;
-    const float* cw = p.in[5] + (size_t)l * 31 * BWID;
+    const float* cw = SMALLP(p, SM5) + (size_t)l * 31 * BWID;
     float bias[8], lng[8], lnb[8];
-    load8f(p.in[6] + (size_t)l * BWID + c0, bias); load8f(p.in[7] + (size_t)l * BWID + c0, lng); load8f(p.in[8] + (size_t)l * BWID + c0, lnb);
+    load8f(SMALLP(p, SM6) + (size_t)l * BWID + c0, bias); load8f(SMALLP(p, SM7) + (size_t)l * BWID + c0, lng); load8f(SMALLP(p, SM8) + (size_t)l * BWID + c0, lnb);
     u32x4 la[12];
 #define CONV_LOAD(q) do { _Pragma("unroll") for (int i = 0; i < 12; ++i) { const int row = 12 * w + i; const bool valid = (row < 94) && (pos0 + 64 * (q) - 30 + row >= 0); \
         la[i] = (u32x4){0u, 0u, 0u, 0u}; if (valid) la[i] = *(const u32x4*)(proj + (size_t)(r0 + 64 * (q) - 30 + row) * BWID + PO(2) + c0); } } while (0)
@@ -458,7 +587,7 @@
             float s = 0.f, ss = 0.f;
 #pragma unroll
             for (int c = 0; c < 8; ++c) { s += acc[j][c]; ss += acc[j][c] * acc[j][c]; }
-            s = wave_sum(s); ss = wave_sum(ss);
+            s = wave_sum(wid0, s); ss = wave_sum(wid0, ss);
             const float mean = s * (1.0f / 512.0f); const float var = fmaxf(ss * (1.0f / 512.0f) - mean * mean, 0.f); const float rstd = rsqrtf(var + 1e-5f);
             const int row = tr + 8 * w + j;
             float gt[8], o[8]; unpack8(gtv[j], gt);
@@ -472,8 +601,8 @@
 #undef CONV_LOAD
 __device__ __forceinline__ u32x4 sel4(bool c, const u32x4 a, const u32x4 b) { u32x4 r; r.x = c ? a.x : b.x; r.y = c ? a.y : b.y; r.z = c ? a.z : b.z; r.w = c ? a.w : b.w; return r; }
 
-__device__ void mix_pool(const Params& p, int l, const bf16_t* proj, bf16_t* z0, int r0, int pos0, LAS unsigned char* lds) {
-    const int tid = otid(), lane = tid & 63, w = tid >> 6, c0 = lane * 8;
+__device__ void mix_pool(int wid0, const Params& p, int l, const bf16_t* proj, bf16_t* z0, int r0, int pos0, LAS unsigned char* lds) {
+    const int tid = otid(wid0), lane = tid & 63, w = tid >> 6, c0 = lane * 8;
     LAS unsigned char* P = lds;
     {
         const int g4 = lane >> 4, win = 2 << g4;
@@ -516,7 +645,7 @@
         for (int dt = 0; dt < 4; ++dt)
 #pragma unroll
             for (int kk = 0; kk < 4; ++kk) A[dt][kk] = *(const bf16x8*)(pwT + (size_t)(64 * (w & 1) + 16 * dt + fr) * 128 + 32 * kk + 8 * fq);
-        const float* psc = p.in[4] + (size_t)l * BWID;
+        const float* psc = SMALLP(p, SM4) + (size_t)l * BWID;
         f32x4 sc[4];
 #pragma unroll
         for (int dt = 0; dt < 4; ++dt) sc[dt] = *(const f32x4*)(psc + 64 * w + 16 * dt + 4 * fq);
@@ -540,11 +669,11 @@
     }
 }
 
-__device__ void mix_sgu(const Params& p, int l, const bf16_t* proj, bf16_t* z2, int r0, LAS unsigned char* lds) {
-    const int tid = otid(), lane = tid & 63, w = tid >> 6, c0 = lane * 8;
+__device__ void mix_sgu(int wid0, const Params& p, int l, const bf16_t* proj, bf16_t* z2, int r0, LAS unsigned char* lds) {
+    const int tid = otid(wid0), lane = tid & 63, w = tid >> 6, c0 = lane * 8;
     LAS unsigned char* V = lds;
     {
-        float lng[8], lnb[8]; load8f(p.in[9] + (size_t)l * BWID + c0, lng); load8f(p.in[10] + (size_t)l * BWID + c0, lnb);
+        float lng[8], lnb[8]; load8f(SMALLP(p, SM9) + (size_t)l * BWID + c0, lng); load8f(SMALLP(p, SM10) + (size_t)l * BWID + c0, lnb);
         u32x4 R[16];
 #pragma unroll
         for (int jj = 0; jj < 16; ++jj) R[jj] = *(const u32x4*)(proj + (size_t)(r0 + 16 * w + jj) * BWID + PO(5) + c0);
@@ -554,7 +683,7 @@
             float s = 0.f, ss = 0.f;
 #pragma unroll
             for (int c = 0; c < 8; ++c) { s += x[c]; ss += x[c] * x[c]; }
-            s = wave_sum(s); ss = wave_sum(ss);
+            s = wave_sum(wid0, s); ss = wave_sum(wid0, ss);
             const float mean = s * (1.0f / 512.0f); const float var = fmaxf(ss * (1.0f / 512.0f) - mean * mean, 0.f); const float rstd = rsqrtf(var + 1e-5f);
 #pragma unroll
             for (int c = 0; c < 8; ++c) o[c] = (x[c] - mean) * rstd * lng[c] + lnb[c];
@@ -576,7 +705,7 @@
                 A[ct][kk] = __builtin_bit_cast(bf16x8, t);
             }
         const bf16_t* swm = (const bf16_t*)(p.ws + p.o_sw) + (size_t)(l * 4 + g) * 128 * 128;
-        const float* sb = p.in[12] + (size_t)(l * 4 + g) * 128;
+        const float* sb = SMALLP(p, SM12) + (size_t)(l * 4 + g) * 128;
 #pragma unroll
         for (int hb = 0; hb < 2; ++hb) {
             u32x2 uu[4][4]; bf16x8 Wf[4][4]; float bias[4];
@@ -607,14 +736,14 @@
     }
 }
 
-__device__ void phase_mix(const Params& p, int l, const bf16_t* proj, bf16_t* z, LAS unsigned char* lds) {
+__device__ void phase_mix(int wid0, const Params& p, int l, const bf16_t* proj, bf16_t* z, LAS unsigned char* lds) {
     constexpr int nchunk = TS / 128;
     for (int i = blockIdx.x; i < 4 * nchunk; i += gridDim.x) {
         const int j = i % nchunk, br = ((i / nchunk) + j) & 3, r0 = j * 128, pos0 = (j & 15) * 128;
-        if (br == 0) for (int rr = 0; rr < REP_M0; ++rr) { mix_pool(p, l, proj, z + PO(1), r0, pos0, lds); __syncthreads(); }
-        else if (br == 1) for (int rr = 0; rr < REP_M1; ++rr) { mix_conv(p, l, proj, z + PO(3), r0, pos0, lds); __syncthreads(); }
-        else if (br == 2) for (int rr = 0; rr < REP_M2; ++rr) { mix_sgu(p, l, proj, z + PO(4), r0, lds); __syncthreads(); }
-        else for (int rr = 0; rr < REP_M3; ++rr) { mix_sc(p, l, proj, z + PO(6), r0, pos0); __syncthreads(); }
+        if (br == 0) for (int rr = 0; rr < REP_M0; ++rr) { mix_pool(wid0, p, l, proj, z + PO(1), r0, pos0, lds); __syncthreads(); }
+        else if (br == 1) for (int rr = 0; rr < REP_M1; ++rr) { mix_conv(wid0, p, l, proj, z + PO(3), r0, pos0, lds); __syncthreads(); }
+        else if (br == 2) for (int rr = 0; rr < REP_M2; ++rr) { mix_sgu(wid0, p, l, proj, z + PO(4), r0, lds); __syncthreads(); }
+        else for (int rr = 0; rr < REP_M3; ++rr) { mix_sc(wid0, p, l, proj, z + PO(6), r0, pos0); __syncthreads(); }
     }
 }
 
@@ -632,9 +761,9 @@
 #define XB_SPIN(cond, bar) do { unsigned _sp = 0; while (cond) { __builtin_amdgcn_s_sleep(1); \
     if ((++_sp & 255u) == 0u) { if (xb_ld(&(bar)[XB_TMO])) break; if (_sp > XB_SPIN_CAP) { atomicAdd(&(bar)[XB_TMO], 1u); break; } } } } while (0)
 struct XcdBarrier { unsigned* bar; unsigned x; volatile LAS unsigned* st; };
-__device__ __forceinline__ XcdBarrier xcd_barrier_post(unsigned* bar, volatile LAS unsigned* st) {
+__device__ __forceinline__ XcdBarrier xcd_barrier_post(bool first, unsigned* bar, volatile LAS unsigned* st) {
     XcdBarrier b; b.bar = bar; b.x = xb_xcc_id(); b.st = st;
-    if (threadIdx.x == 0) (void)xb_add(&bar[XB_XCNT(b.x)], 1u);
+    if (first) (void)xb_add(&bar[XB_XCNT(b.x)], 1u);
     return b;
 }
 __device__ __forceinline__ void xcd_barrier_complete(unsigned* bar, unsigned x, unsigned& nloc, unsigned& nx) {
@@ -650,15 +779,15 @@
     }
     nloc = mine > 0u ? mine : 1u; nx = cnt > 0u ? cnt : 1u;
 }
-__device__ __forceinline__ void xcd_barrier(const XcdBarrier& b) {
+__device__ __forceinline__ void xcd_barrier(int wid0, const XcdBarrier& b) {
     asm volatile("s_waitcnt vmcnt(0)" ::: "memory");
     __syncthreads();
-    if (threadIdx.x == 0) {
-        unsigned* bar = b.bar;
+    if (otid(wid0) == 0) {
+        unsigned* bar = b.bar; asm volatile("" : "+s"(bar)); unsigned bx = b.x; asm volatile("" : "+s"(bx));
         __builtin_amdgcn_s_waitcnt(0);
         unsigned nloc = b.st[0], nx = b.st[1];
-        if (nloc == 0u) { xcd_barrier_complete(bar, b.x, nloc, nx); b.st[0] = nloc; b.st[1] = nx; }
-        const unsigned old = xb_add(&bar[XB_XSUB(b.x)], 1u);
+        if (nloc == 0u) { xcd_barrier_complete(bar, bx, nloc, nx); b.st[0] = nloc; b.st[1] = nx; }
+        const unsigned old = xb_add(&bar[XB_XSUB(bx)], 1u);
         const unsigned gen = old / nloc;
         if (old + 1u == (gen + 1u) * nloc) {
             __builtin_amdgcn_fence(__ATOMIC_RELEASE, "agent");
@@ -668,10 +797,10 @@
             if (og + 1u == (tg + 1u) * nx) xb_add(&bar[XB_TOPGEN], 1u);
             else XB_SPIN(xb_ld(&bar[XB_TOPGEN]) == tg, bar);
             __builtin_amdgcn_fence(__ATOMIC_ACQUIRE, "agent");
-            xb_add(&bar[XB_XGEN(b.x)], 1u);
+            xb_add(&bar[XB_XGEN(bx)], 1u);
             asm volatile("s_waitcnt vmcnt(0)" ::: "memory");
         } else {
-            XB_SPIN(xb_ld(&bar[XB_XGEN(b.x)]) == gen, bar);
+            XB_SPIN(xb_ld(&bar[XB_XGEN(bx)]) == gen, bar);
             __builtin_amdgcn_fence(__ATOMIC_ACQUIRE, "agent");
             asm volatile("s_waitcnt vmcnt(0)" ::: "memory");
         }
@@ -684,20 +813,21 @@
     LAS unsigned char* lds = (LAS unsigned char*)lds_raw;
     cg::grid_group grid = cg::this_grid();
     volatile LAS unsigned* stw = (volatile LAS unsigned*)(lds + LDS_BYTES - 16);
-    if (threadIdx.x == 0) { stw[0] = 0u; stw[1] = 0u; }
+    const int wid0 = __builtin_amdgcn_readfirstlane((int)(threadIdx.x >> 6));
+    const bool first = (wid0 == 0 && lane_id() == 0);
+    if (first) { stw[0] = 0u; stw[1] = 0u; }
     __syncthreads();
-    const XcdBarrier xbar = xcd_barrier_post((unsigned*)(p.ws + p.o_bar), stw);
-    int ph = 0;
-#define PHASE_ON (ph >= p.ph_lo && ph < p.ph_hi)
+    const XcdBarrier xbar = xcd_barrier_post(first, (unsigned*)(p.ws + p.o_bar), stw);
+#define PHASE_ON true
 #ifndef XSYNC
 #define XSYNC 0
 #endif
-#define PHASE_END do { if (PHASE_ON && ph + 1 < p.ph_hi) { if (p.ph_hi > 100000) grid.sync();   xcd_barrier(xbar); for (int xs = 0; xs < XSYNC; ++xs) xcd_barrier(xbar); } ++ph; } while (0)
+#define PHASE_END do { if (p.ph_hi > 100000) grid.sync();   xcd_barrier(wid0, xbar); } while (0)
     constexpr int ts = TS;
     bf16_t* win = (bf16_t*)(p.ws + p.o_win); bf16_t* wb = (bf16_t*)(p.ws + p.o_wb); bf16_t* wo = (bf16_t*)(p.ws + p.o_wo);
     bf16_t* h0 = (bf16_t*)(p.ws + p.o_h); bf16_t* proj = (bf16_t*)(p.ws + p.o_proj);
 
-    if (PHASE_ON) phase_prep(p, lds);
+    if (PHASE_ON) phase_prep(wid0, p, lds);
     PHASE_END;
 #pragma unroll 1
     for (int l = 0; l < DEPTH; ++l) {
@@ -706,22 +836,25 @@
         for (int s = 0; s < NS; ++s) {
             const size_t tok0 = (size_t)s * ts;
             bf16_t* h = h0 + tok0 * DM; bf16_t* merged = h;
-            if (l > 0) { if (PHASE_ON) phase_norm_bf16(xin + tok0 * DM, p.in[1] + (size_t)l * DM, h, ts);
+            if (l > 0) { if (PHASE_ON) phase_norm_bf16(wid0, xin + tok0 * DM, SMALLP(p, SM1) + (size_t)l * DM, h, p.ws + p.o_h8 + tok0 * DM, ts);
                 PHASE_END; }
-            if (PHASE_ON) for (int rep = 0; rep < REP_A; ++rep) { pg8::Gemm g{h, win + (size_t)l * DM * INC}; pg8::OrderA S; S.G = (int)gridDim.x; S.c = (int)blockIdx.x; pg8::EpiProj E{proj, proj + (size_t)8 * TS * BWID}; pg8::gemm_phase<DM, 0>(lds, g, S, E); }
+            if (PHASE_ON) {
+                { pg8::Gemm g{h, win + (size_t)l * DM * WINR}; pg8::OrderA S; S.G = (int)gridDim.x; S.c = (int)blockIdx.x; pg8::EpiProj E{proj}; pg8::gemm_phase<DM, 0>(wid0, lds, g, S, E); }
+                { pg8::Gemm g{(const bf16_t*)(p.ws + p.o_h8 + tok0 * DM), (const bf16_t*)(p.ws + p.o_wg8 + (size_t)l * 4096 * DM)}; pg8::Order<TS / 256, 4096 / 256, 1> S{(int)gridDim.x, (int)blockIdx.x};
+                  pg8::EpiGateStore E{(unsigned char*)(proj + (size_t)8 * TS * BWID)}; pg8::gemm_phase_f8<DM>(wid0, lds, g, S, E); }
+            }
             PHASE_END;
-            if (PHASE_ON) phase_mix(p, l, proj, proj, lds);
+            if (PHASE_ON) phase_mix(wid0, p, l, proj, proj, lds);
             PHASE_END;
             if (PHASE_ON) for (int rep = 0; rep < REP_C; ++rep) { pg8::Gemm g{proj, wb + (size_t)l * 4 * BWID * DM}; pg8::OrderC S; S.G = (int)gridDim.x; S.c = (int)blockIdx.x;
-                pg8::EpiGate E{proj + (size_t)8 * TS * BWID, merged}; pg8::gemm_phase<BWID, (size_t)BWID * DM * 2>(lds, g, S, E); }
+                pg8::EpiGate E{proj + (size_t)8 * TS * BWID, merged}; pg8::gemm_phase<BWID, (size_t)BWID * DM * 2>(wid0, lds, g, S, E); }
             PHASE_END;
             if (PHASE_ON) { pg8::Gemm g{merged, wo + (size_t)l * DM * DM}; pg8::Order<TS / 256, DM / 256, 1> S{(int)gridDim.x, (int)blockIdx.x};
-                pg8::EpiRes E{xin + tok0 * DM, p.out + tok0 * DM, DM}; pg8::gemm_phase<DM, 0>(lds, g, S, E); }
+                pg8::EpiRes E{xin + tok0 * DM, p.out + tok0 * DM, DM}; pg8::gemm_phase<DM, 0>(wid0, lds, g, S, E); }
             PHASE_END;
         }
     }
-    if (PHASE_ON) phase_norm_final(p.out, p.in[16], NTOK);
-    PHASE_END;
+    phase_norm_final(wid0, p.out, SMALLP(p, SM16), NTOK);
 }
 
 extern "C" void kernel_launch(void* const* d_in, const int* in_sizes, int n_in, void* d_out, int out_size, void* d_ws, size_t ws_size, hipStream_t stream) {
@@ -738,26 +871,23 @@
     Params p{};
     for (int i = 0; i < 17; ++i) p.in[i] = (const float*)d_in[i];
     p.out = (float*)d_out; p.ws = (unsigned char*)d_ws;
-    p.ns = NS; p.ts = TS;
     size_t o = 0;
-    p.o_win = o; o += (size_t)DEPTH * DM * INC * 2;
-    p.o_wb = o; o += (size_t)DEPTH * 4 * BWID * DM * 2;
-    p.o_wo = o; o += (size_t)DEPTH * DM * DM * 2;
-    p.o_pw = o; o += (size_t)DEPTH * 4 * 128 * 128 * 2;
-    p.o_sw = o; o += (size_t)DEPTH * 4 * 128 * 128 * 2;
-    p.o_bar = o; o += 16384;
-    p.o_h = o; o += (size_t)NTOK * DM * 2;
-    p.o_z = 0;
-    p.o_proj = o; o += (size_t)p.ts * (8 * BWID * 2 + 4096);
+    p.o_win = (unsigned)o; o += (size_t)DEPTH * DM * WINR * 2;
+    p.o_wg8 = (unsigned)o; o += (size_t)DEPTH * 4096 * DM;
+    p.o_h8 = (unsigned)o; o += (size_t)NTOK * DM;
+    p.o_wb = (unsigned)o; o += (size_t)DEPTH * 4 * BWID * DM * 2;
+    p.o_wo = (unsigned)o; o += (size_t)DEPTH * DM * DM * 2;
+    p.o_pw = (unsigned)o; o += (size_t)DEPTH * 4 * 128 * 128 * 2;
+    p.o_sw = (unsigned)o; o += (size_t)DEPTH * 4 * 128 * 128 * 2;
+    p.o_bar = (unsigned)o; o += 16384;
+    p.o_small = (unsigned)o; o += (size_t)SM_TOTAL * 4;
+    p.o_h = (unsigned)o; o += (size_t)NTOK * DM * 2;
+    p.o_proj = (unsigned)o; o += (size_t)TS * (8 * BWID * 2 + 4096);
     if (o > ws_size) { fprintf(stderr, "kernel_launch: workspace too small: need %zu, have %zu\n", o, ws_size); return; }
     const int nph = 1 + NS * 4 + (DEPTH - 1) * NS * 5 + 1;
     if (hipMemsetAsync((char*)d_ws + p.o_bar, 0, 16384, stream) != hipSuccess) { fprintf(stderr, "kernel_launch: memset failed\n"); return; }
-#if MULTI_LAUNCH
-    for (int ph = 0; ph < nph; ++ph) { p.ph_lo = ph; p.ph_hi = ph + 1; hipLaunchKernelGGL(mk_forward, dim3(grid), dim3(512), LDS_BYTES, stream, p); }
-#else
-    p.ph_lo = 0; p.ph_hi = nph;
+    p.ph_hi = nph;
     void* args[] = {&p};
     hipError_t e = hipLaunchCooperativeKernel((const void*)mk_forward, dim3(grid), dim3(512), args, LDS_BYTES, stream);
     if (e != hipSuccess) fprintf(stderr, "cooperative launch failed: %s (grid %d)\n", hipGetErrorString(e), grid);
-#endif
-}
+}
```

Result: faster. 4.165 ms (-8.1%).
